# Kernel optimization log

Measured on AMD Instinct MI355X. Metric: run time of the kernel, lower is better.

Reference implementation:

```python
"""Hybrid diffusion / flow-matching backbone: one inference step over two request groups that share all weights.

Each of the DEPTH layers runs four parallel token mixers on the same adaLN-modulated input, taken from one combined input projection:
  A  2-D neighbourhood attention with a learned relative-position bias,
  B  grouped-query attention with RMS-normalised q/k and 2-D axial rotary positions,
  C  short gated convolution,
  D  multi-scale centred pooling.
Each branch is projected to D_MODEL, the branches are merged by per-channel sigmoid gates, and one output projection follows. Next comes a DeepNorm post-LayerNorm residual, then an expert-choice SwiGLU mixture of experts with a second DeepNorm post-LayerNorm residual.

Context tokens read only context tokens and are modulated by c_ctx. Latent tokens read their latent keys plus all cached context keys in one softmax and are modulated by c.

Inputs:
  x_prompt    (BATCH, SEQ, D_MODEL)          context tokens of new requests (group i)
  x_sample    (DEC_BATCH, DEC_SEQ, D_MODEL)  noisy latent tokens, grid width GRID_W (group ii)
  cache_na_k, cache_na_v    (DEC_BATCH, DEPTH, PAST_LEN, NA_HEADS, HEAD_DIM)
  cache_gqa_k, cache_gqa_v  (DEC_BATCH, DEPTH, PAST_LEN, GQA_KV_HEADS, HEAD_DIM)  (keys RMS-normalised, no position)
  c           (DEC_BATCH, D_MODEL)           conditioning vector of the latent requests
  c_ctx       (D_MODEL,)                     learned modulation vector of context tokens
  weights, each stacked with a leading DEPTH axis.

Returns the tuple
  (y_prompt    (BATCH, SEQ, D_MODEL),
   y_sample    (DEC_BATCH, DEC_SEQ, D_MODEL),
   state_na_k  (BATCH, DEPTH, SEQ, NA_HEADS, HEAD_DIM),
   state_na_v  (BATCH, DEPTH, SEQ, NA_HEADS, HEAD_DIM),
   state_gqa_k (BATCH, DEPTH, SEQ, GQA_KV_HEADS, HEAD_DIM),
   state_gqa_v (BATCH, DEPTH, SEQ, GQA_KV_HEADS, HEAD_DIM))
"""
import functools
import jax, jax.numpy as jnp
from jax import lax
import numpy as np

D_MODEL = 1024
BATCH = 32
SEQ = 256
DEPTH = 4
DEC_BATCH = 8
DEC_SEQ = 2048
PAST_LEN = 512

GRID_W = 64
HEAD_DIM = 64
NA_HEADS = 8
NA_WIN_R = 8
NA_WIN_C = 16
GQA_HEADS = 8
GQA_KV_HEADS = 2
BRANCH_W = 512
N_BRANCH = 4
CONV_K = 3
POOL_WINDOWS = (2, 4, 8, 16)
POOL_GROUPS = 4
POOL_GW = BRANCH_W // POOL_GROUPS
N_EXPERTS = 16
EXPERT_FF = 1024
EC_CAPACITY = 2
Q_BLOCK = 128
ROPE_THETA = 10000.0
LN_EPS = 1e-6
RMS_EPS = 1e-6
N_MOD = 6
ADA_INIT = 0.5
DEEPNORM_ALPHA = (2 * DEPTH) ** 0.25
DEEPNORM_BETA = (8 * DEPTH) ** -0.25
NA_W = NA_HEADS * HEAD_DIM
GQA_QW = GQA_HEADS * HEAD_DIM
GQA_KW = GQA_KV_HEADS * HEAD_DIM
IN_SIZES = (NA_W, NA_W, NA_W, GQA_QW, GQA_KW, GQA_KW, BRANCH_W, BRANCH_W, BRANCH_W, BRANCH_W, N_BRANCH * D_MODEL)
IN_OFFSETS = tuple(int(v) for v in np.cumsum(IN_SIZES)[:-1])
IN_W = int(sum(IN_SIZES))


def layer_norm(x, g, b):
    xf = x.astype(jnp.float32)
    mu = jnp.mean(xf, -1, keepdims=True)
    var = jnp.mean(jnp.square(xf - mu), -1, keepdims=True)
    return ((xf - mu) * lax.rsqrt(var + LN_EPS) * g + b).astype(x.dtype)


def rms_norm(x, g):
    xf = x.astype(jnp.float32)
    return (xf * lax.rsqrt(jnp.mean(xf * xf, -1, keepdims=True) + RMS_EPS) * g).astype(x.dtype)


def adaln(cvec, w, b):
    return jnp.einsum("bd,dk->bk", jax.nn.silu(cvec), w) + b


def modulate(x, shift, scale):
    return x * (1 + scale) + shift


def _rotate(xh, ang):
    x1, x2 = jnp.split(xh.astype(jnp.float32), 2, axis=-1)
    cos = jnp.cos(ang)[None, :, None, :]
    sin = jnp.sin(ang)[None, :, None, :]
    return jnp.concatenate([x1 * cos - x2 * sin, x1 * sin + x2 * cos], -1)


def axial_rope(x):
    """2-D axial rotary: first half of head dims rotate with row t // GRID_W, second half with column t % GRID_W."""
    L = x.shape[1]
    t = jnp.arange(L)
    n_freq = HEAD_DIM // 4
    inv = ROPE_THETA ** (-jnp.arange(n_freq, dtype=jnp.float32) / n_freq)
    ang_r = (t // GRID_W).astype(jnp.float32)[:, None] * inv
    ang_c = (t % GRID_W).astype(jnp.float32)[:, None] * inv
    xr, xc = jnp.split(x, 2, axis=-1)
    return jnp.concatenate([_rotate(xr, ang_r), _rotate(xc, ang_c)], -1).astype(x.dtype)


def blocked_attention(q, k, v):
    """Bidirectional softmax attention, queries in Q_BLOCK blocks.
    q (B, Lq, H, dh); k, v (B, Lk, G, dh) with H = G * R.  Returns (B, Lq, H * dh)."""
    B, Lq, H, dh = q.shape
    G = k.shape[2]
    R = H // G
    scale = dh ** -0.5
    nb = Lq // Q_BLOCK
    qb = q.reshape(B, nb, Q_BLOCK, G, R, dh).transpose(1, 0, 2, 3, 4, 5)

    def one_block(qi):
        s = jnp.einsum("bqgrd,bkgd->bgrqk", qi, k, preferred_element_type=jnp.float32) * scale
        p = jax.nn.softmax(s, axis=-1).astype(v.dtype)
        return jnp.einsum("bgrqk,bkgd->bqgrd", p, v)

    o = lax.map(one_block, qb)
    return o.transpose(1, 0, 2, 3, 4, 5).reshape(B, Lq, H * dh)


def neighbourhood_attention(q, k, v, kc, vc, rpb):
    """Latent 2-D neighbourhood attention plus all context keys in one softmax.
    q, k, v (B, L, H, dh) on a (L // GRID_W, GRID_W) grid; kc, vc (B, P, H, dh) context;
    rpb (H, 2*NA_WIN_R-1, 2*NA_WIN_C-1) bias over 2-D offsets (latent keys only)."""
    B, L, H, dh = q.shape
    rows = L // GRID_W
    wr = min(NA_WIN_R, rows)
    wc = NA_WIN_C
    scale = dh ** -0.5
    qg = q.reshape(B, rows, GRID_W, H, dh).transpose(1, 0, 2, 3, 4)
    kg = k.reshape(B, rows, GRID_W, H, dh)
    vg = v.reshape(B, rows, GRID_W, H, dh)
    cols = np.arange(GRID_W)
    col_start = np.clip(cols - wc // 2, 0, GRID_W - wc)
    col_idx = col_start[:, None] + np.arange(wc)[None, :]
    col_rel = col_idx - cols[:, None] + (NA_WIN_C - 1)
    row_starts = jnp.asarray(np.clip(np.arange(rows) - wr // 2, 0, rows - wr), jnp.int32)
    row_ids = jnp.arange(rows, dtype=jnp.int32)

    def one_row(args):
        qr, r, rs = args
        k_rows = lax.dynamic_slice_in_dim(kg, rs, wr, axis=1)
        v_rows = lax.dynamic_slice_in_dim(vg, rs, wr, axis=1)
        k_win = k_rows[:, :, col_idx]
        v_win = v_rows[:, :, col_idx]
        row_rel = rs + jnp.arange(wr) - r + (NA_WIN_R - 1)
        bias = rpb[:, row_rel[:, None, None], col_rel[None, :, :]]
        s_loc = jnp.einsum("bqhd,biqjhd->bhqij", qr, k_win, preferred_element_type=jnp.float32) * scale
        s_loc = s_loc + bias.transpose(0, 2, 1, 3)[None]
        s_ctx = jnp.einsum("bqhd,bphd->bhqp", qr, kc, preferred_element_type=jnp.float32) * scale
        s = jnp.concatenate([s_loc.reshape(B, H, GRID_W, wr * wc), s_ctx], axis=-1)
        p = jax.nn.softmax(s, axis=-1).astype(v.dtype)
        p_loc = p[..., : wr * wc].reshape(B, H, GRID_W, wr, wc)
        p_ctx = p[..., wr * wc:]
        return (jnp.einsum("bhqij,biqjhd->bqhd", p_loc, v_win)
                + jnp.einsum("bhqp,bphd->bqhd", p_ctx, vc))

    o = lax.map(one_row, (qg, row_ids, row_starts))
    return o.transpose(1, 0, 2, 3, 4).reshape(B, L, H * dh)


def short_conv(xb, xc, xh, w, b):
    """y = B * conv3(C * h), depthwise centred width-3 convolution over positions."""
    u = xc * xh
    y = lax.conv_general_dilated(u, w[:, None, :], window_strides=(1,),
                                 padding=[(CONV_K // 2, CONV_K // 2)],
                                 dimension_numbers=("NWC", "WIO", "NWC"),
                                 feature_group_count=BRANCH_W) + b
    return xb * y


def multiscale_pool(u, w_grp, scale):
    """Four channel groups: centred mean over 2/4/8/16 positions minus the token, per-group linear, per-channel scale."""
    B, L, _ = u.shape
    uf = u.astype(jnp.float32)
    cs = jnp.concatenate([jnp.zeros((B, 1, BRANCH_W), jnp.float32), jnp.cumsum(uf, axis=1)], axis=1)
    t = jnp.arange(L)
    outs = []
    for g, win in enumerate(POOL_WINDOWS):
        lo = jnp.clip(t - win // 2, 0, L)
        hi = jnp.clip(t + win // 2, 0, L)
        sl = slice(g * POOL_GW, (g + 1) * POOL_GW)
        csg = cs[..., sl]
        cnt = (hi - lo).astype(jnp.float32)[None, :, None]
        outs.append((csg[:, hi] - csg[:, lo]) / cnt - uf[..., sl])
    pooled = jnp.stack(outs, axis=2).astype(u.dtype)
    mixed = jnp.einsum("blgc,gcd->blgd", pooled, w_grp)
    return mixed.reshape(B, L, BRANCH_W) * scale


def merge_branches(branches, gate_logits, w_branch, w_out):
    """Project each branch to D_MODEL, merge with per-channel sigmoid gates, then one output projection."""
    B, L, _ = gate_logits.shape
    bstack = jnp.stack(branches, axis=2)
    proj = jnp.einsum("blnc,ncd->blnd", bstack, w_branch)
    gates = jax.nn.sigmoid(gate_logits.reshape(B, L, N_BRANCH, D_MODEL))
    merged = jnp.sum(gates * proj, axis=2)
    return jnp.einsum("bld,de->ble", merged, w_out)


def split_inputs(h, w_in):
    return jnp.split(jnp.einsum("bld,dk->blk", h, w_in), IN_OFFSETS, axis=-1)


def mixer_context(h, p):
    """Context path: every mixer reads context tokens only; no positions."""
    B, L, _ = h.shape
    (na_q, na_k, na_v, g_q, g_k, g_v, cv_b, cv_c, cv_h, pl_u, gate_logits) = split_inputs(h, p["w_in"])
    na_q = na_q.reshape(B, L, NA_HEADS, HEAD_DIM)
    na_k = na_k.reshape(B, L, NA_HEADS, HEAD_DIM)
    na_v = na_v.reshape(B, L, NA_HEADS, HEAD_DIM)
    o_na = blocked_attention(na_q, na_k, na_v)
    g_q = rms_norm(g_q.reshape(B, L, GQA_HEADS, HEAD_DIM), p["qn_g"])
    g_k = rms_norm(g_k.reshape(B, L, GQA_KV_HEADS, HEAD_DIM), p["kn_g"])
    g_v = g_v.reshape(B, L, GQA_KV_HEADS, HEAD_DIM)
    o_gqa = blocked_attention(g_q, g_k, g_v)
    o_conv = short_conv(cv_b, cv_c, cv_h, p["conv_w"], p["conv_b"])
    o_pool = multiscale_pool(pl_u, p["pool_w"], p["pool_scale"])
    y = merge_branches((o_na, o_gqa, o_conv, o_pool), gate_logits, p["w_branch"], p["w_out"])
    return y, (na_k, na_v, g_k, g_v)


def mixer_latent(h, p, na_kc, na_vc, gqa_kc, gqa_vc):
    """Latent path: latent tokens read latent keys (grid positions) plus all cached context keys."""
    B, L, _ = h.shape
    (na_q, na_k, na_v, g_q, g_k, g_v, cv_b, cv_c, cv_h, pl_u, gate_logits) = split_inputs(h, p["w_in"])
    o_na = neighbourhood_attention(na_q.reshape(B, L, NA_HEADS, HEAD_DIM),
                                   na_k.reshape(B, L, NA_HEADS, HEAD_DIM),
                                   na_v.reshape(B, L, NA_HEADS, HEAD_DIM),
                                   na_kc, na_vc, p["na_rpb"])
    g_q = axial_rope(rms_norm(g_q.reshape(B, L, GQA_HEADS, HEAD_DIM), p["qn_g"]))
    g_k = axial_rope(rms_norm(g_k.reshape(B, L, GQA_KV_HEADS, HEAD_DIM), p["kn_g"]))
    g_v = g_v.reshape(B, L, GQA_KV_HEADS, HEAD_DIM)
    o_gqa = blocked_attention(g_q, jnp.concatenate([g_k, gqa_kc], axis=1),
                              jnp.concatenate([g_v, gqa_vc], axis=1))
    o_conv = short_conv(cv_b, cv_c, cv_h, p["conv_w"], p["conv_b"])
    o_pool = multiscale_pool(pl_u, p["pool_w"], p["pool_scale"])
    y = merge_branches((o_na, o_gqa, o_conv, o_pool), gate_logits, p["w_branch"], p["w_out"])
    return y, None


def expert_choice_moe(x, w_router, w_gate, w_up, w_down):
    """Expert-choice routing over all tokens of x as one routed set; each expert takes its top-C tokens."""
    B, L, D = x.shape
    n = B * L
    cap = EC_CAPACITY * n // N_EXPERTS
    xt = x.reshape(n, D)
    aff = jax.nn.softmax(jnp.einsum("nd,de->ne", xt, w_router, preferred_element_type=jnp.float32), axis=-1)
    g, idx = lax.top_k(aff.T, cap)
    xs = xt[idx]
    hdn = jax.nn.silu(jnp.einsum("ecd,edf->ecf", xs, w_gate)) * jnp.einsum("ecd,edf->ecf", xs, w_up)
    ye = jnp.einsum("ecf,efd->ecd", hdn, w_down) * g[..., None].astype(x.dtype)
    y = jnp.zeros_like(xt).at[idx.reshape(-1)].add(ye.reshape(-1, D))
    return y.reshape(B, L, D)


def post_norm_layer(x, mod, mix_fn, p):
    """x <- LN(alpha*x + gate*mixer(mod(x))); x <- LN(alpha*x + gate*moe(mod(x)))."""
    shift1, scale1, gate1, shift2, scale2, gate2 = jnp.split(mod, N_MOD, axis=-1)
    y_mix, ctx = mix_fn(modulate(x, shift1, scale1))
    x = layer_norm(DEEPNORM_ALPHA * x + gate1 * y_mix, p["ln1_g"], p["ln1_b"])
    y_ff = expert_choice_moe(modulate(x, shift2, scale2), p["w_router"], p["w_gate"], p["w_up"], p["w_down"])
    x = layer_norm(DEEPNORM_ALPHA * x + gate2 * y_ff, p["ln2_g"], p["ln2_b"])
    return x, ctx


def setup_inputs(seed: int = 0) -> dict:
    key = jax.random.key(seed)
    ks = jax.random.split(key, 32)
    nrm = lambda k, s: jax.random.normal(k, s, jnp.float32)
    D = D_MODEL
    return {
        "x_prompt": nrm(ks[0], (BATCH, SEQ, D)),
        "x_sample": nrm(ks[1], (DEC_BATCH, DEC_SEQ, D)),
        "cache_na_k": nrm(ks[2], (DEC_BATCH, DEPTH, PAST_LEN, NA_HEADS, HEAD_DIM)),
        "cache_na_v": nrm(ks[3], (DEC_BATCH, DEPTH, PAST_LEN, NA_HEADS, HEAD_DIM)),
        "cache_gqa_k": nrm(ks[4], (DEC_BATCH, DEPTH, PAST_LEN, GQA_KV_HEADS, HEAD_DIM)),
        "cache_gqa_v": nrm(ks[5], (DEC_BATCH, DEPTH, PAST_LEN, GQA_KV_HEADS, HEAD_DIM)),
        "c": nrm(ks[6], (DEC_BATCH, D)),
        "c_ctx": nrm(ks[7], (D,)),
        "w_ada": nrm(ks[8], (DEPTH, D, N_MOD * D)) * (ADA_INIT * D ** -0.5),
        "b_ada": nrm(ks[9], (DEPTH, N_MOD * D)) * 0.01,
        "w_in": nrm(ks[10], (DEPTH, D, IN_W)) * D ** -0.5,
        "na_rpb": nrm(ks[11], (DEPTH, NA_HEADS, 2 * NA_WIN_R - 1, 2 * NA_WIN_C - 1)) * 0.1,
        "qn_g": 1.0 + 0.01 * nrm(ks[12], (DEPTH, HEAD_DIM)),
        "kn_g": 1.0 + 0.01 * nrm(ks[13], (DEPTH, HEAD_DIM)),
        "conv_w": nrm(ks[14], (DEPTH, CONV_K, BRANCH_W)) * CONV_K ** -0.5,
        "conv_b": nrm(ks[15], (DEPTH, BRANCH_W)) * 0.01,
        "pool_w": nrm(ks[16], (DEPTH, POOL_GROUPS, POOL_GW, POOL_GW)) * POOL_GW ** -0.5,
        "pool_scale": 1.0 + 0.01 * nrm(ks[17], (DEPTH, BRANCH_W)),
        "w_branch": nrm(ks[18], (DEPTH, N_BRANCH, BRANCH_W, D)) * BRANCH_W ** -0.5,
        "w_out": nrm(ks[19], (DEPTH, D, D)) * (DEEPNORM_BETA * D ** -0.5),
        "ln1_g": 1.0 + 0.01 * nrm(ks[20], (DEPTH, D)),
        "ln1_b": 0.01 * nrm(ks[21], (DEPTH, D)),
        "ln2_g": 1.0 + 0.01 * nrm(ks[22], (DEPTH, D)),
        "ln2_b": 0.01 * nrm(ks[23], (DEPTH, D)),
        "w_router": nrm(ks[24], (DEPTH, D, N_EXPERTS)) * D ** -0.5,
        "w_gate": nrm(ks[25], (DEPTH, N_EXPERTS, D, EXPERT_FF)) * D ** -0.5,
        "w_up": nrm(ks[26], (DEPTH, N_EXPERTS, D, EXPERT_FF)) * D ** -0.5,
        "w_down": nrm(ks[27], (DEPTH, N_EXPERTS, EXPERT_FF, D)) * (DEEPNORM_BETA * EXPERT_FF ** -0.5),
    }


def reference(x_prompt, x_sample, cache_na_k, cache_na_v, cache_gqa_k, cache_gqa_v, c, c_ctx,
              w_ada, b_ada, w_in, na_rpb, qn_g, kn_g, conv_w, conv_b, pool_w, pool_scale,
              w_branch, w_out, ln1_g, ln1_b, ln2_g, ln2_b, w_router, w_gate, w_up, w_down):
    y_p = x_prompt
    y_s = x_sample
    na_k_list, na_v_list, gqa_k_list, gqa_v_list = [], [], [], []
    for l in range(DEPTH):
        p = {"w_in": w_in[l], "na_rpb": na_rpb[l], "qn_g": qn_g[l], "kn_g": kn_g[l],
             "conv_w": conv_w[l], "conv_b": conv_b[l], "pool_w": pool_w[l], "pool_scale": pool_scale[l],
             "w_branch": w_branch[l], "w_out": w_out[l], "ln1_g": ln1_g[l], "ln1_b": ln1_b[l],
             "ln2_g": ln2_g[l], "ln2_b": ln2_b[l], "w_router": w_router[l], "w_gate": w_gate[l],
             "w_up": w_up[l], "w_down": w_down[l]}
        mod_ctx = adaln(c_ctx[None, :], w_ada[l], b_ada[l])[:, None, :]
        mod_lat = adaln(c, w_ada[l], b_ada[l])[:, None, :]
        y_p, (k_na, v_na, k_g, v_g) = post_norm_layer(y_p, mod_ctx, functools.partial(mixer_context, p=p), p)
        na_k_list.append(k_na)
        na_v_list.append(v_na)
        gqa_k_list.append(k_g)
        gqa_v_list.append(v_g)
        mix_lat = functools.partial(mixer_latent, p=p, na_kc=cache_na_k[:, l], na_vc=cache_na_v[:, l],
                                    gqa_kc=cache_gqa_k[:, l], gqa_vc=cache_gqa_v[:, l])
        y_s, _ = post_norm_layer(y_s, mod_lat, mix_lat, p)
    state_na_k = jnp.stack(na_k_list, axis=1)
    state_na_v = jnp.stack(na_v_list, axis=1)
    state_gqa_k = jnp.stack(gqa_k_list, axis=1)
    state_gqa_v = jnp.stack(gqa_v_list, axis=1)
    return (y_p, y_s, state_na_k, state_na_v, state_gqa_k, state_gqa_v)
```

## Files before the change

### kernel.hip

```cpp
#include <hip/hip_runtime.h>
#include <cstdio>
#include <cstdint>

#ifndef MK_ONE_LAUNCH
#define MK_ONE_LAUNCH 1
#endif

#define LAS __attribute__((address_space(3)))
typedef unsigned short bf16_t;
typedef short bf16x8 __attribute__((ext_vector_type(8)));
typedef float f32x4 __attribute__((ext_vector_type(4)));
typedef float f32x16 __attribute__((ext_vector_type(16)));
typedef unsigned u32x4 __attribute__((ext_vector_type(4)));
typedef unsigned u32x2 __attribute__((ext_vector_type(2)));

constexpr int D = 1024, NCTX = 8192, NLAT = 16384, NTOK = 24576, DEPTH = 4, INW = 8448;
constexpr int C_NAQ = 0, C_NAK = 512, C_NAV = 1024, C_GQ = 1536, C_GK = 2048, C_GV = 2176, C_CVB = 2304, C_CVC = 2816, C_CVH = 3328, C_PLU = 3840, C_GATE = 4352;
constexpr int BRW = 2048;
constexpr float ALPHA = 1.6817928305074290f;
constexpr float LOG2E = 1.4426950408889634f;
constexpr float C2 = 0.125f * 1.4426950408889634f;
constexpr size_t O_X = 0, O_SNAK = (size_t)NTOK * D, O_SNAV = O_SNAK + 16777216, O_SGK = O_SNAV + 16777216, O_SGV = O_SGK + 4194304, O_END = O_SGV + 4194304;
constexpr size_t MiB = 1u << 20;
constexpr size_t WS_CTL = 0, CTL_BYTES = 1 * MiB;
constexpr size_t WS_MOD = 1 * MiB;
constexpr size_t WS_ROPE = 2 * MiB - 16384;
constexpr size_t WS_AFF = 2 * MiB, WS_AFFT = WS_AFF + 1572864, WS_SLOT = WS_AFFT + 1572864, WS_IDX = WS_SLOT + 1572864;
constexpr size_t WS_WI = 8 * MiB, WS_WBR = 74 * MiB, WS_WO = 90 * MiB, WS_WGU = 98 * MiB, WS_WD = 354 * MiB;
constexpr size_t WS_CNAK = 482 * MiB, WS_CNAV = 498 * MiB, WS_CGK = 514 * MiB, WS_CGV = 518 * MiB;
constexpr size_t WS_H = 522 * MiB, WS_BIG = 570 * MiB, WS_V = WS_BIG, WS_HDN = WS_BIG + 96 * MiB, WS_YE = WS_BIG + 192 * MiB;
constexpr size_t WS_BR = 966 * MiB, WS_MRG = 1062 * MiB, WS_XB = 1110 * MiB, WS_END = 1158 * MiB;
static_assert(WS_IDX + 49152 * 4 <= WS_WI && WS_BIG + (size_t)NTOK * INW * 2 <= WS_BR, "ws map");
constexpr int CW_BAR = 4096;
constexpr int RING_BYTES = 131072, MISC_OFF = RING_BYTES + 320, LDS_BYTES = 147456;

struct Args { const float* in[28]; float* out; unsigned char* ws; int ph_lo, ph_hi; };
enum { I_XP = 0, I_XS, I_CNAK, I_CNAV, I_CGK, I_CGV, I_C, I_CCTX, I_WADA, I_BADA, I_WIN, I_RPB, I_QNG, I_KNG, I_CONVW, I_CONVB, I_POOLW, I_POOLS, I_WBR, I_WOUT, I_LN1G, I_LN1B, I_LN2G, I_LN2B, I_WR, I_WG, I_WU, I_WDN };

#define LDS_WAIT() asm volatile("s_waitcnt lgkmcnt(0)" ::: "memory")
__device__ __forceinline__ unsigned cvt_pk_bf16(float lo, float hi) { unsigned r; asm("v_cvt_pk_bf16_f32 %0, %1, %2" : "=v"(r) : "v"(lo), "v"(hi)); return r; }
typedef _Float16 h16x2 __attribute__((ext_vector_type(2)));
__device__ __forceinline__ unsigned cvt_pk_f16(float lo, float hi) { const h16x2 v = {(_Float16)lo, (_Float16)hi}; return __builtin_bit_cast(unsigned, v); }
__device__ __forceinline__ float h16lo(unsigned w) { return (float)__builtin_bit_cast(h16x2, w)[0]; }
__device__ __forceinline__ float h16hi(unsigned w) { return (float)__builtin_bit_cast(h16x2, w)[1]; }
__device__ __forceinline__ float bflo(unsigned w) { return __uint_as_float(w << 16); }
__device__ __forceinline__ float bfhi(unsigned w) { return __uint_as_float(w & 0xffff0000u); }
__device__ __forceinline__ int opaque_v(int v) { asm volatile("" : "+v"(v)); return v; }
__device__ __forceinline__ int opaque_s(int v) { v = __builtin_amdgcn_readfirstlane(v); asm volatile("" : "+s"(v)); return v; }
__device__ __forceinline__ float wave_sum(float v) {
#pragma unroll
    for (int o = 1; o < 64; o <<= 1) v += __shfl_xor(v, o);
    return v;
}
__device__ __forceinline__ float fast_exp2(float x) { return __builtin_amdgcn_exp2f(x); }
__device__ __forceinline__ float sigmoidf_(float z) { return __builtin_amdgcn_rcpf(1.0f + fast_exp2(-z * LOG2E)); }
__device__ __forceinline__ int modrow_of_tok(int tok) { return tok < NCTX ? 0 : 1 + ((tok - NCTX) >> 11); }

#define XB_TMO      128
#define XB_XCNT(j)  (256  + 64 * (j))
#define XB_XSUB(j)  (1280 + 64 * (j))
#define XB_XGEN(j)  (2304 + 64 * (j))
#define XB_TOP      3328
#define XB_TOPGEN   3392
#define XCD_BAR_WORDS 3456
#define XB_SPIN_CAP (1u << 18)
__device__ __forceinline__ unsigned xb_ld(unsigned* p)              { return __hip_atomic_load(p, __ATOMIC_RELAXED, __HIP_MEMORY_SCOPE_AGENT); }
__device__ __forceinline__ unsigned xb_add(unsigned* p, unsigned v) { return __hip_atomic_fetch_add(p, v, __ATOMIC_RELAXED, __HIP_MEMORY_SCOPE_AGENT); }
__device__ __forceinline__ unsigned xb_xcc_id() { return (unsigned)__builtin_amdgcn_s_getreg((3 << 11) | 20) & 0xFu; }
#define XB_SPIN(cond, bar) do { unsigned _sp = 0; while (cond) { __builtin_amdgcn_s_sleep(1); \
    if ((++_sp & 255u) == 0u) { if (xb_ld(&(bar)[XB_TMO])) break; if (_sp > XB_SPIN_CAP) { atomicAdd(&(bar)[XB_TMO], 1u); break; } } } } while (0)
struct XcdBarrier { unsigned* bar; unsigned x; volatile LAS unsigned* st; };
__device__ __forceinline__ XcdBarrier xcd_barrier_post(unsigned* bar, volatile LAS unsigned* st) {
    XcdBarrier b; b.bar = bar; b.x = xb_xcc_id(); b.st = st;
    if (threadIdx.x == 0) (void)xb_add(&bar[XB_XCNT(b.x)], 1u);
    return b;
}
__device__ __forceinline__ void xcd_barrier_complete(unsigned* bar, unsigned x, unsigned& nloc, unsigned& nx) {
    const unsigned G = gridDim.x * gridDim.y * gridDim.z;
    unsigned sum, cnt, mine, sp = 0u;
    for (;;) {
        sum = 0u; cnt = 0u; mine = 0u;
#pragma unroll
        for (unsigned j = 0; j < 16; ++j) { const unsigned c = xb_ld(&bar[XB_XCNT(j)]); sum += c; cnt += (c > 0u) ? 1u : 0u; mine = (j == x) ? c : mine; }
        if (sum == G) break;
        __builtin_amdgcn_s_sleep(1);
        if ((++sp & 255u) == 0u) { if (xb_ld(&bar[XB_TMO])) break; if (sp > XB_SPIN_CAP) { atomicAdd(&bar[XB_TMO], 1u); break; } }
    }
    nloc = mine > 0u ? mine : 1u; nx = cnt > 0u ? cnt : 1u;
}
__device__ __forceinline__ void xcd_barrier(const XcdBarrier& b) {
    asm volatile("s_waitcnt vmcnt(0)" ::: "memory");
    __syncthreads();
    if (threadIdx.x == 0) {
        unsigned* bar = b.bar;
        __builtin_amdgcn_s_waitcnt(0);
        unsigned nloc = b.st[0], nx = b.st[1];
        if (nloc == 0u) { xcd_barrier_complete(bar, b.x, nloc, nx); b.st[0] = nloc; b.st[1] = nx; }
        const unsigned old = xb_add(&bar[XB_XSUB(b.x)], 1u);
        const unsigned gen = old / nloc;
        if (old + 1u == (gen + 1u) * nloc) {
            __builtin_amdgcn_fence(__ATOMIC_RELEASE, "agent");
            asm volatile("s_waitcnt vmcnt(0)" ::: "memory");
            const unsigned og = xb_add(&bar[XB_TOP], 1u);
            const unsigned tg = og / nx;
            if (og + 1u == (tg + 1u) * nx) xb_add(&bar[XB_TOPGEN], 1u);
            else XB_SPIN(xb_ld(&bar[XB_TOPGEN]) == tg, bar);
            __builtin_amdgcn_fence(__ATOMIC_ACQUIRE, "agent");
            xb_add(&bar[XB_XGEN(b.x)], 1u);
            asm volatile("s_waitcnt vmcnt(0)" ::: "memory");
        } else {
            XB_SPIN(xb_ld(&bar[XB_XGEN(b.x)]) == gen, bar);
            __builtin_amdgcn_fence(__ATOMIC_ACQUIRE, "agent");
            asm volatile("s_waitcnt vmcnt(0)" ::: "memory");
        }
    }
    __syncthreads();
}

namespace pg8 {
constexpr int BM = 256, BK = 64, HALF = 128, HTB = HALF * BK * 2, STAGE_BYTES = 8 * HTB;
__device__ __forceinline__ int lds_byte(int r, int c) { const int st = (r >> 4) * 2 + (c >> 5), rr = r & 15, cc = c & 31, ob = rr * 64 + cc * 2; return st * 1024 + (ob ^ (((ob >> 9) & 1) << 5)); }
__device__ __forceinline__ void stage_rc(int b, int& R, int& C) { const int st = b / 1024, sb = b % 1024, swz = sb ^ (((sb >> 9) & 1) << 5); R = (st >> 1) * 16 + swz / 64; C = (st & 1) * 32 + (swz % 64) / 2; }
__device__ __forceinline__ int perm32(int rho) { const int n = rho >> 4, i = rho & 15; return 8 * (i >> 2) + 4 * n + (i & 3); }
__device__ __forceinline__ int xcd_remap(int L, int nwg) { const int q = nwg >> 3, r = nwg & 7, xcd = L & 7, off = L >> 3; return (xcd < r ? xcd * (q + 1) : r * (q + 1) + (xcd - r) * q) + off; }

struct GUnit { const char* A; const char* B; int pm, pn, aux, rowbase; };

template <class Epi, class Sched>
__device__ __forceinline__ void gemm_phase(LAS unsigned char* lds, const int K, const Sched& S, const Epi& E) {
    const int tid = opaque_v((int)threadIdx.x), wid = __builtin_amdgcn_readfirstlane(tid >> 6), lane = tid & 63, wr = wid >> 2, wc = wid & 3, fr = lane & 15, fq = lane >> 4;
    const int nt = K / BK;
    int sR[2], sC[2]; unsigned voffB[2];
#pragma unroll
    for (int i = 0; i < 2; ++i) { int R, C; stage_rc(tid * 16 + i * 8192, R, C); const int Rb = Epi::PERM ? ((R & ~31) + perm32(R & 31)) : R; sR[i] = R; sC[i] = C; voffB[i] = (unsigned)(Rb * K + C) * 2u; }
    const size_t kstep = (size_t)(BK * 2);
    const size_t hstep = (size_t)HALF * K * 2;
    const unsigned ldsw = (unsigned)wid * 1024u;
    const int aoff = lds_byte(wr * 64 + fr, fq * 8), boff = lds_byte(wc * 32 + fr, fq * 8);
#define PG8_SA(b, h) (((b) * 2 + (h)) * HTB)
#define PG8_SB(b, h) ((4 + (b) * 2 + (h)) * HTB)
#define PG8_STAGE(bufoff, gbase, v0, v1) do { \
        __builtin_amdgcn_global_load_lds((const unsigned*)((const char*)(gbase) + (v0)), (LAS unsigned*)(lds + (bufoff) + ldsw), 16, 0, 0); \
        __builtin_amdgcn_global_load_lds((const unsigned*)((const char*)(gbase) + (v1)), (LAS unsigned*)(lds + (bufoff) + ldsw + 8192), 16, 0, 0); } while (0)
#define PG8_STAGE_B(bufoff, gbase) PG8_STAGE(bufoff, gbase, voffB[0], voffB[1])
#define PG8_LDA(dst, b, h) do { _Pragma("unroll") for (int m = 0; m < 4; ++m) _Pragma("unroll") for (int k = 0; k < 2; ++k) dst[m][k] = *(const LAS bf16x8*)(lds + PG8_SA(b, h) + aoff + m * 2048 + k * 1024); } while (0)
#define PG8_LDB(dst, b, h) do { _Pragma("unroll") for (int n = 0; n < 2; ++n) _Pragma("unroll") for (int k = 0; k < 2; ++k) dst[n][k] = *(const LAS bf16x8*)(lds + PG8_SB(b, h) + boff + n * 2048 + k * 1024); } while (0)
#define PG8_MMA(ai, bj, At, Bt) do { __builtin_amdgcn_s_setprio(1); _Pragma("unroll") for (int m = 0; m < 4; ++m) _Pragma("unroll") for (int n = 0; n < 2; ++n) _Pragma("unroll") for (int k = 0; k < 2; ++k) \
        acc[ai][bj][m][n] = __builtin_amdgcn_mfma_f32_16x16x32_bf16(Bt[n][k], At[m][k], acc[ai][bj][m][n], 0, 0, 0); __builtin_amdgcn_s_setprio(0); } while (0)
#define PG8_WAIT_V(n) asm volatile("s_waitcnt vmcnt(" #n ")" ::: "memory")
#define PG8_WAIT_L(n) asm volatile("s_waitcnt lgkmcnt(" #n ")" ::: "memory")
#define PG8_BAR __builtin_amdgcn_s_barrier()
#define PG8_SCHED __builtin_amdgcn_sched_barrier(0)
    GUnit cur, nxt; int ui = 0;
    if (!S.next(0, cur)) return;
    f32x4 acc[2][2][4][2];
#pragma unroll
    for (int a = 0; a < 2; ++a)
#pragma unroll
        for (int b = 0; b < 2; ++b)
#pragma unroll
            for (int m = 0; m < 4; ++m)
#pragma unroll
                for (int n = 0; n < 2; ++n) acc[a][b][m][n] = (f32x4){0.f, 0.f, 0.f, 0.f};
    bf16x8 At[4][2], B0[2][2], B1[2][2];
    unsigned vA00, vA01, vA10, vA11, vN00 = 0, vN01 = 0, vN10 = 0, vN11 = 0;
    vA00 = S.a_off(cur, sR[0], sC[0]); vA01 = S.a_off(cur, sR[1], sC[1]);
    if constexpr (Sched::GATHER) { vA10 = S.a_off(cur, HALF + sR[0], sC[0]); vA11 = S.a_off(cur, HALF + sR[1], sC[1]); } else { vA10 = vA00; vA11 = vA01; }
    const size_t hA = Sched::GATHER ? (size_t)0 : S.a_hstep();
    const char* cA = cur.A; const char* cB = cur.B;
    PG8_STAGE_B(PG8_SB(0, 0), cB); PG8_STAGE_B(PG8_SB(0, 1), cB + hstep); PG8_STAGE(PG8_SA(0, 0), cA, vA00, vA01); PG8_STAGE(PG8_SA(0, 1), cA + hA, vA10, vA11);
    if (wr == 1) PG8_BAR;
    PG8_WAIT_V(2); PG8_BAR;
    PG8_STAGE_B(PG8_SB(1, 0), cB + kstep); PG8_STAGE(PG8_SA(1, 0), cA + kstep, vA00, vA01); PG8_STAGE_B(PG8_SB(1, 1), cB + hstep + kstep);
    PG8_WAIT_V(6); PG8_BAR;
    for (;;) {
        const bool has_next = S.next(ui + 1, nxt);
        const char* nA = has_next ? nxt.A : cA; const char* nB = has_next ? nxt.B : cB;
        if constexpr (Sched::GATHER) { vN00 = vA00; vN01 = vA01; vN10 = vA10; vN11 = vA11;
            if (has_next) { vN00 = S.a_off(nxt, sR[0], sC[0]); vN01 = S.a_off(nxt, sR[1], sC[1]); vN10 = S.a_off(nxt, HALF + sR[0], sC[0]); vN11 = S.a_off(nxt, HALF + sR[1], sC[1]); } }
        for (int t = 0; t < nt; t += 2) {
            const bool last = (t == nt - 2);
            const char* a1 = cA + (size_t)(t + 1) * kstep;
            const char* a2 = last ? nA : cA + (size_t)(t + 2) * kstep; const char* b2 = last ? nB : cB + (size_t)(t + 2) * kstep;
            const char* a3 = a2 + kstep; const char* b3 = b2 + kstep;
            PG8_LDB(B0, 0, 0); PG8_LDB(B1, 0, 1); PG8_SCHED; PG8_LDA(At, 0, 0); PG8_STAGE(PG8_SA(1, 1), a1 + hA, vA10, vA11);
            if constexpr (Sched::GATHER) { if (last) { vA00 = vN00; vA01 = vN01; vA10 = vN10; vA11 = vN11; } }
            PG8_WAIT_V(8); PG8_WAIT_L(0); PG8_BAR; PG8_MMA(0, 0, At, B0); PG8_MMA(0, 1, At, B1); PG8_BAR; PG8_SCHED;
            PG8_LDA(At, 0, 1); PG8_STAGE_B(PG8_SB(0, 0), b2); PG8_STAGE_B(PG8_SB(0, 1), b2 + hstep); PG8_STAGE(PG8_SA(0, 0), a2, vA00, vA01);
            PG8_WAIT_V(8); PG8_WAIT_L(0); PG8_BAR; PG8_MMA(1, 0, At, B0); PG8_MMA(1, 1, At, B1); PG8_BAR; PG8_SCHED;
            PG8_LDB(B0, 1, 0); PG8_LDB(B1, 1, 1); PG8_SCHED; PG8_LDA(At, 1, 0); PG8_STAGE(PG8_SA(0, 1), a2 + hA, vA10, vA11);
            PG8_WAIT_V(8); PG8_WAIT_L(0); PG8_BAR; PG8_MMA(0, 0, At, B0); PG8_MMA(0, 1, At, B1); PG8_BAR; PG8_SCHED;
            PG8_LDA(At, 1, 1); PG8_STAGE_B(PG8_SB(1, 0), b3); PG8_STAGE_B(PG8_SB(1, 1), b3 + hstep); PG8_STAGE(PG8_SA(1, 0), a3, vA00, vA01);
            PG8_WAIT_V(8); PG8_WAIT_L(0); PG8_BAR; PG8_MMA(1, 0, At, B0); PG8_MMA(1, 1, At, B1); PG8_BAR; PG8_SCHED;
        }
        if (wr == 0) PG8_BAR;
        const bool reset = E(acc, cur, wr, wc, fr, fq);
        if (!has_next) break;
        if (reset) {
#pragma unroll
            for (int a = 0; a < 2; ++a)
#pragma unroll
                for (int b = 0; b < 2; ++b)
#pragma unroll
                    for (int m = 0; m < 4; ++m)
#pragma unroll
                        for (int n = 0; n < 2; ++n) acc[a][b][m][n] = (f32x4){0.f, 0.f, 0.f, 0.f};
        }
        cur = nxt; cA = nA; cB = nB; ++ui;
        if (wr == 1) PG8_BAR;
    }
    PG8_WAIT_V(0);
    PG8_BAR;
#undef PG8_SA
#undef PG8_SB
#undef PG8_STAGE
#undef PG8_STAGE_B
#undef PG8_LDA
#undef PG8_LDB
#undef PG8_MMA
#undef PG8_WAIT_V
#undef PG8_WAIT_L
#undef PG8_BAR
#undef PG8_SCHED
}

struct SchedLin {
    static constexpr bool GATHER = false;
    int G, c, nM, nN, nsub; const char* A; const char* B; int lda, K; size_t asub, bsub;
    __device__ __forceinline__ size_t a_hstep() const { return (size_t)HALF * lda * 2; }
    __device__ __forceinline__ bool next(int i, GUnit& u) const {
        const int j = i / nsub, nb = i - j * nsub; const int L = j * G + c; const int nwg = nM * nN; if (L >= nwg) return false;
        const int wg = xcd_remap(L, nwg), nig = 8 * nN, gid = wg / nig, fm = gid * 8, rem = wg - gid * nig, gsz = (nM - fm) < 8 ? (nM - fm) : 8;
        u.pm = fm + rem % gsz; u.pn = rem / gsz; u.aux = nb; u.rowbase = u.pm * BM;
        u.A = A + (size_t)u.pm * BM * lda * 2 + nb * asub; u.B = B + (size_t)u.pn * BM * K * 2 + nb * bsub; return true;
    }
    __device__ __forceinline__ unsigned a_off(const GUnit&, int row, int col) const { return (unsigned)(row * lda + col) * 2u; }
};
struct SchedGU {
    static constexpr bool GATHER = true;
    int G, c; const char* H; const char* W; const int* idx;
    __device__ __forceinline__ size_t a_hstep() const { return 0; }
    __device__ __forceinline__ bool next(int i, GUnit& u) const {
        const int L = i * G + c; if (L >= 1536) return false;
        const int wg = xcd_remap(L, 1536); int e, pm, pn, lb;
        if (wg < 1024) { e = wg >> 6; const int r = wg & 63; pm = r & 7; pn = r >> 3; lb = 16384 + e * 2048; }
        else { const int w2 = wg - 1024; e = w2 >> 5; const int r = w2 & 31; pm = r & 3; pn = r >> 2; lb = e * 1024; }
        u.pm = pm; u.pn = pn; u.aux = e; u.rowbase = lb + pm * BM; u.A = H; u.B = W + ((size_t)e * 2048 + (size_t)pn * BM) * 1024 * 2; return true;
    }
    __device__ __forceinline__ unsigned a_off(const GUnit& u, int row, int col) const { return (unsigned)(idx[u.rowbase + row] * 1024 + col) * 2u; }
};
struct SchedDown {
    static constexpr bool GATHER = false;
    int G, c; const char* A; const char* W;
    __device__ __forceinline__ size_t a_hstep() const { return (size_t)HALF * 1024 * 2; }
    __device__ __forceinline__ bool next(int i, GUnit& u) const {
        const int L = i * G + c; if (L >= 768) return false;
        const int wg = xcd_remap(L, 768); const int pm = wg >> 2, pn = wg & 3; const int e = pm < 64 ? (pm >> 2) : ((pm - 64) >> 3);
        u.pm = pm; u.pn = pn; u.aux = e; u.rowbase = pm * BM; u.A = A + (size_t)pm * BM * 1024 * 2; u.B = W + ((size_t)e * 1024 + (size_t)pn * BM) * 1024 * 2; return true;
    }
    __device__ __forceinline__ unsigned a_off(const GUnit&, int row, int col) const { return (unsigned)(row * 1024 + col) * 2u; }
};

struct EpiWin {
    static constexpr bool PERM = true; bf16_t* BIG; float* out; int layer;
    __device__ __forceinline__ bool operator()(f32x4 (&acc)[2][2][4][2], const GUnit& u, int wr, int wc, int fr, int fq) const {
        const int pm = u.pm, pn = u.pn; const bool gate = pn >= 17;
#pragma unroll
        for (int bj = 0; bj < 2; ++bj) {
            const int col = pn * BM + bj * HALF + wc * 32 + 8 * fq;
            float* sp = nullptr; int spitch = 0, scol = 0;
            if (pm < 32) {
                if (col >= C_NAK && col < C_NAV) { sp = out + O_SNAK; spitch = 512; scol = col - C_NAK; }
                else if (col >= C_NAV && col < C_GQ) { sp = out + O_SNAV; spitch = 512; scol = col - C_NAV; }
                else if (col >= C_GV && col < C_CVB) { sp = out + O_SGV; spitch = 128; scol = col - C_GV; }
            }
#pragma unroll
            for (int ai = 0; ai < 2; ++ai)
#pragma unroll
                for (int m = 0; m < 4; ++m) {
                    const int t = ai * HALF + wr * 64 + m * 16 + fr; const size_t row = (size_t)pm * BM + t;
                    f32x4 v0 = acc[ai][bj][m][0], v1 = acc[ai][bj][m][1];
                    if (gate) {
#pragma unroll
                        for (int j = 0; j < 4; ++j) { v0[j] = fmaxf(sigmoidf_(v0[j]), 1e-30f); v1[j] = fmaxf(sigmoidf_(v1[j]), 1e-30f); }
                    }
                    u32x4 w; w.x = cvt_pk_bf16(v0[0], v0[1]); w.y = cvt_pk_bf16(v0[2], v0[3]); w.z = cvt_pk_bf16(v1[0], v1[1]); w.w = cvt_pk_bf16(v1[2], v1[3]);
                    *(u32x4*)(BIG + row * INW + col) = w;
                    if (sp) { float* o = sp + ((size_t)(pm * 4 + layer) * 256 + t) * spitch + scol; *(f32x4*)o = v0; *(f32x4*)(o + 4) = v1; }
                }
        }
        return true;
    }
};
struct EpiBranch {
    static constexpr bool PERM = true; const bf16_t* BIG; bf16_t* MRG;
    __device__ __forceinline__ bool operator()(f32x4 (&acc)[2][2][4][2], const GUnit& u, int wr, int wc, int fr, int fq) const {
        const int nb = u.aux; const bool last = nb == 3; const int dofs = last ? 0 : 1024;
#pragma unroll
        for (int ai = 0; ai < 2; ++ai) {
            const size_t row0 = (size_t)u.pm * BM + ai * HALF + wr * 64 + fr; const int col0 = u.pn * BM + wc * 32 + 8 * fq;
            const bf16_t* gp = BIG + row0 * INW + C_GATE + nb * 1024 + col0;
#pragma unroll
            for (int bj = 0; bj < 2; ++bj) {
                u32x4 g0[4], g1[4];
#pragma unroll
                for (int m = 0; m < 4; ++m) { g0[m] = *(const u32x4*)(gp + (size_t)m * 16 * INW + bj * HALF); g1[m] = *(const u32x4*)(gp + (size_t)m * 16 * INW + bj * HALF + dofs); }
#pragma unroll
                for (int m = 0; m < 4; ++m) {
                    const u32x4 a = g0[m], b = g1[m];
                    float s[8] = {bflo(a.x), bfhi(a.x), bflo(a.y), bfhi(a.y), bflo(a.z), bfhi(a.z), bflo(a.w), bfhi(a.w)};
                    const float d[8] = {bflo(b.x), bfhi(b.x), bflo(b.y), bfhi(b.y), bflo(b.z), bfhi(b.z), bflo(b.w), bfhi(b.w)};
#pragma unroll
                    for (int j = 0; j < 8; ++j) s[j] = last ? s[j] : s[j] * __builtin_amdgcn_rcpf(d[j]);
                    f32x4 v0 = acc[ai][bj][m][0], v1 = acc[ai][bj][m][1];
#pragma unroll
                    for (int j = 0; j < 4; ++j) { v0[j] *= s[j]; v1[j] *= s[4 + j]; }
                    acc[ai][bj][m][0] = v0; acc[ai][bj][m][1] = v1;
                    if (last) { u32x4 w; w.x = cvt_pk_bf16(v0[0], v0[1]); w.y = cvt_pk_bf16(v0[2], v0[3]); w.z = cvt_pk_bf16(v1[0], v1[1]); w.w = cvt_pk_bf16(v1[2], v1[3]);
                        *(u32x4*)(MRG + (row0 + m * 16) * D + col0 + bj * HALF) = w; }
                }
                asm volatile("" ::: "memory");
            }
        }
        return last;
    }
};
struct EpiWout {
    static constexpr bool PERM = true; const bf16_t* x; const float* mod; bf16_t* V;
    __device__ __forceinline__ bool operator()(f32x4 (&acc)[2][2][4][2], const GUnit& u, int wr, int wc, int fr, int fq) const {
        const int mr = u.pm < 32 ? 0 : 1 + ((u.pm - 32) >> 3); const float* g1 = mod + mr * 6144 + 2048;
#pragma unroll
        for (int bj = 0; bj < 2; ++bj) {
            const int col = u.pn * BM + bj * HALF + wc * 32 + 8 * fq; const f32x4 gv0 = *(const f32x4*)(g1 + col), gv1 = *(const f32x4*)(g1 + col + 4);
            const size_t off0 = ((size_t)u.pm * BM + wr * 64 + fr) * D + col;
#pragma unroll
            for (int ai = 0; ai < 2; ++ai) {
                u32x4 xv[4];
#pragma unroll
                for (int m = 0; m < 4; ++m) xv[m] = *(const u32x4*)(x + off0 + (size_t)(ai * HALF + m * 16) * D);
#pragma unroll
                for (int m = 0; m < 4; ++m) { const u32x4 a = xv[m]; const f32x4 x0 = {h16lo(a.x), h16hi(a.x), h16lo(a.y), h16hi(a.y)}, x1 = {h16lo(a.z), h16hi(a.z), h16lo(a.w), h16hi(a.w)};
                    const f32x4 v0 = ALPHA * x0 + gv0 * acc[ai][bj][m][0], v1 = ALPHA * x1 + gv1 * acc[ai][bj][m][1];
                    u32x4 w; w.x = cvt_pk_f16(v0[0], v0[1]); w.y = cvt_pk_f16(v0[2], v0[3]); w.z = cvt_pk_f16(v1[0], v1[1]); w.w = cvt_pk_f16(v1[2], v1[3]);
                    *(u32x4*)(V + off0 + (size_t)(ai * HALF + m * 16) * D) = w; }
                asm volatile("" ::: "memory");
            }
        }
        return true;
    }
};
struct EpiGU {
    static constexpr bool PERM = true; bf16_t* HDN;
    __device__ __forceinline__ bool operator()(f32x4 (&acc)[2][2][4][2], const GUnit& u, int wr, int wc, int fr, int fq) const {
#pragma unroll
        for (int ai = 0; ai < 2; ++ai)
#pragma unroll
            for (int m = 0; m < 4; ++m) { const size_t row = (size_t)u.rowbase + ai * HALF + wr * 64 + m * 16 + fr; float h[8];
#pragma unroll
                for (int n = 0; n < 2; ++n)
#pragma unroll
                    for (int j = 0; j < 4; ++j) { const float g = acc[ai][0][m][n][j], up = acc[ai][1][m][n][j]; h[4 * n + j] = g * sigmoidf_(g) * up; }
                u32x4 w; w.x = cvt_pk_bf16(h[0], h[1]); w.y = cvt_pk_bf16(h[2], h[3]); w.z = cvt_pk_bf16(h[4], h[5]); w.w = cvt_pk_bf16(h[6], h[7]);
                *(u32x4*)(HDN + row * 1024 + u.pn * HALF + wc * 32 + 8 * fq) = w; }
        return true;
    }
};
struct EpiDown {
    static constexpr bool PERM = true; bf16_t* YE;
    __device__ __forceinline__ bool operator()(f32x4 (&acc)[2][2][4][2], const GUnit& u, int wr, int wc, int fr, int fq) const {
#pragma unroll
        for (int ai = 0; ai < 2; ++ai)
#pragma unroll
            for (int m = 0; m < 4; ++m) { const size_t row = (size_t)u.rowbase + ai * HALF + wr * 64 + m * 16 + fr;
#pragma unroll
                for (int bj = 0; bj < 2; ++bj) { const f32x4 v0 = acc[ai][bj][m][0], v1 = acc[ai][bj][m][1];
                    u32x4 w; w.x = cvt_pk_bf16(v0[0], v0[1]); w.y = cvt_pk_bf16(v0[2], v0[3]); w.z = cvt_pk_bf16(v1[0], v1[1]); w.w = cvt_pk_bf16(v1[2], v1[3]);
                    *(u32x4*)(YE + row * 1024 + u.pn * BM + bj * HALF + wc * 32 + 8 * fq) = w; } }
        return true;
    }
};
}

struct AUnit { int opitch; const bf16_t* q; bf16_t* o; const bf16_t* k0; const bf16_t* v0; const bf16_t* k1; const bf16_t* v1; int pitch0, pitch1, nt0, nt1, na, qrow0, krow0; const float* rpb; };
constexpr int KP = 72;
constexpr int VPB = 192;
constexpr int ATT_KBUF = 64 * KP * 2, ATT_VBUF = 64 * VPB, ATT_K = 0, ATT_V = 2 * ATT_KBUF, ATT_RPB = ATT_V + 2 * ATT_VBUF;
typedef short v4i16_t __attribute__((ext_vector_type(4)));
__device__ __forceinline__ u32x2 vtr(const LAS unsigned char* p) { return __builtin_bit_cast(u32x2, __builtin_amdgcn_ds_read_tr16_b64_v4i16((LAS v4i16_t*)p)); }

template <int VAR, bool NA> __device__ __forceinline__ void attn_unit(LAS unsigned char* lds, const AUnit& u) {
    const int tid = opaque_v((int)threadIdx.x), lane = tid & 63, r32 = lane & 31, hh = lane >> 5; const int wid = __builtin_amdgcn_readfirstlane(tid >> 6);
    LAS float* rpbS = (LAS float*)(lds + ATT_RPB);
    bf16x8 qf[4];
    { const bf16_t* qp = u.q + (size_t)(wid * 32 + r32) * INW + hh * 8;
#pragma unroll
      for (int ks = 0; ks < 4; ++ks) qf[ks] = *(const bf16x8*)(qp + ks * 16); }
    if (NA) for (int i = tid; i < 465; i += 512) rpbS[i] = u.rpb[i];
    asm volatile("" :: "v"(qf[0]), "v"(qf[1]), "v"(qf[2]), "v"(qf[3]));
    const int skey = tid >> 3, sch = tid & 7, NT = u.nt0 + u.nt1;
    u32x4 kA, vA, kB, vB;
#define ATT_LOAD(t, KR, VR) do { if (VAR & 4) break; const bf16_t *kp_, *vp_; if ((t) < u.nt0) { const size_t o_ = (size_t)((t) * 64 + skey) * u.pitch0 + sch * 8; kp_ = u.k0 + o_; vp_ = u.v0 + o_; } \
        else { const size_t o_ = (size_t)(((t) - u.nt0) * 64 + skey) * u.pitch1 + sch * 8; kp_ = u.k1 + o_; vp_ = u.v1 + o_; } KR = *(const u32x4*)kp_; VR = *(const u32x4*)vp_; } while (0)
#define ATT_WRITE(b, KR, VR) do { if (VAR & 4) break; *(LAS u32x4*)(lds + ATT_K + (b) * ATT_KBUF + skey * (KP * 2) + sch * 16) = KR; *(LAS u32x4*)(lds + ATT_V + (b) * ATT_VBUF + skey * VPB + sch * 16) = VR; } while (0)
#define ATT_SYNC() do { asm volatile("s_waitcnt lgkmcnt(0)" ::: "memory"); if (!(VAR & 16)) __builtin_amdgcn_s_barrier(); asm volatile("" ::: "memory"); } while (0)
    ATT_LOAD(0, kA, vA); if (NT > 1) ATT_LOAD(1, kB, vB);
    ATT_WRITE(0, kA, vA);
    ATT_SYNC();
    float mrun = -1e30f, lrun = 0.f; f32x16 o0 = {}, o1 = {};
    const int qr = u.qrow0 + (wid >> 1), qc = 32 * (wid & 1) + r32;
    const int rs = min(max(qr - 4, 0), 24), cs = min(max(qc - 8, 0), 48);
    const int vtoff = (4 * hh + ((lane & 15) >> 2)) * VPB + (16 * ((lane >> 4) & 1) + 4 * (lane & 3)) * 2;
#define ATT_COMPUTE(t) do { \
        const bool local = NA && (t) < u.nt0; const int krow = u.krow0 + (t); \
        const bool active = !local || (krow >= rs && krow < rs + 8); \
        if (active) { \
            const LAS unsigned char* Kb = lds + ATT_K + ((t) & 1) * ATT_KBUF; const LAS unsigned char* Vb = lds + ATT_V + ((t) & 1) * ATT_VBUF + vtoff; \
            f32x16 p0 = {}, p1 = {}; \
            _Pragma("unroll") for (int ks = 0; ks < 4; ++ks) { \
                const bf16x8 a0 = *(const LAS bf16x8*)(Kb + r32 * (KP * 2) + (ks * 16 + hh * 8) * 2); \
                const bf16x8 a1 = *(const LAS bf16x8*)(Kb + (32 + r32) * (KP * 2) + (ks * 16 + hh * 8) * 2); \
                if (VAR & 8) { p0[ks] += __builtin_bit_cast(f32x4, a0)[0]; p1[ks] += __builtin_bit_cast(f32x4, a1)[1]; } else { \
                p0 = __builtin_amdgcn_mfma_f32_32x32x16_bf16(a0, qf[ks], p0, 0, 0, 0); \
                p1 = __builtin_amdgcn_mfma_f32_32x32x16_bf16(a1, qf[ks], p1, 0, 0, 0); } } \
            if (!(VAR & 2)) { float rsum; \
              if (local) { \
                const LAS float* br = rpbS + (krow - qr + 7) * 31 + (15 - qc); \
                _Pragma("unroll") for (int i = 0; i < 16; ++i) { const int kc = (i & 3) + 8 * (i >> 2) + 4 * hh; \
                    { const bool ok = kc >= cs && kc < cs + 16; const float b = ok ? br[kc] : 0.f; p0[i] = ok ? p0[i] * C2 + b * LOG2E : -INFINITY; } \
                    { const int kc1 = kc + 32; const bool ok = kc1 >= cs && kc1 < cs + 16; const float b = ok ? br[kc1] : 0.f; p1[i] = ok ? p1[i] * C2 + b * LOG2E : -INFINITY; } } \
                float mt = __builtin_fmaxf(p0[0], p1[0]); \
                _Pragma("unroll") for (int i = 1; i < 16; ++i) mt = __builtin_fmaxf(__builtin_fmaxf(mt, p0[i]), p1[i]); \
                mt = fmaxf(mt, __shfl_xor(mt, 32)); \
                if (__any(mt > mrun + 8.0f)) { const float mn = fmaxf(mrun, mt), al = fast_exp2(mrun - mn); mrun = mn; lrun *= al; \
                    _Pragma("unroll") for (int i = 0; i < 16; ++i) { o0[i] *= al; o1[i] *= al; } } \
                _Pragma("unroll") for (int i = 0; i < 16; ++i) { p0[i] = fast_exp2(p0[i] - mrun); p1[i] = fast_exp2(p1[i] - mrun); } \
              } else { \
                float mt = __builtin_fmaxf(p0[0], p1[0]); \
                _Pragma("unroll") for (int i = 1; i < 16; ++i) mt = __builtin_fmaxf(__builtin_fmaxf(mt, p0[i]), p1[i]); \
                mt = fmaxf(mt, __shfl_xor(mt, 32)) * C2; \
                if (__any(mt > mrun + 8.0f)) {                   \
                    const float mn = fmaxf(mrun, mt), al = fast_exp2(mrun - mn); mrun = mn; lrun *= al; \
                    _Pragma("unroll") for (int i = 0; i < 16; ++i) { o0[i] *= al; o1[i] *= al; } } \
                const float nm = -mrun; \
                _Pragma("unroll") for (int i = 0; i < 16; ++i) { p0[i] = fast_exp2(__builtin_fmaf(p0[i], C2, nm)); p1[i] = fast_exp2(__builtin_fmaf(p1[i], C2, nm)); } \
              } \
              { typedef float f32x2_ __attribute__((ext_vector_type(2))); f32x2_ sa = {p0[0], p0[1]}, sb = {p1[0], p1[1]}; \
                _Pragma("unroll") for (int i = 2; i < 16; i += 2) { sa += (f32x2_){p0[i], p0[i + 1]}; sb += (f32x2_){p1[i], p1[i + 1]}; } \
                sa += sb; rsum = sa[0] + sa[1]; } \
              lrun += rsum; } \
            bf16x8 pf[4]; \
            _Pragma("unroll") for (int s = 0; s < 2; ++s) { \
                u32x4 w; w.x = cvt_pk_bf16(p0[8 * s + 0], p0[8 * s + 1]); w.y = cvt_pk_bf16(p0[8 * s + 2], p0[8 * s + 3]); w.z = cvt_pk_bf16(p0[8 * s + 4], p0[8 * s + 5]); w.w = cvt_pk_bf16(p0[8 * s + 6], p0[8 * s + 7]); \
                pf[s] = __builtin_bit_cast(bf16x8, w); \
                u32x4 x; x.x = cvt_pk_bf16(p1[8 * s + 0], p1[8 * s + 1]); x.y = cvt_pk_bf16(p1[8 * s + 2], p1[8 * s + 3]); x.z = cvt_pk_bf16(p1[8 * s + 4], p1[8 * s + 5]); x.w = cvt_pk_bf16(p1[8 * s + 6], p1[8 * s + 7]); \
                pf[2 + s] = __builtin_bit_cast(bf16x8, x); } \
            _Pragma("unroll") for (int s = 0; s < 4; ++s) { \
                const LAS unsigned char* vp = Vb + 16 * s * VPB; \
                { const u32x2 lo = vtr(vp), hi = vtr(vp + 8 * VPB); const u32x4 w = {lo.x, lo.y, hi.x, hi.y}; \
                  if (VAR & 8) o0[s] += __builtin_bit_cast(f32x4, w)[0] * __builtin_bit_cast(f32x4, pf[s])[1]; else o0 = __builtin_amdgcn_mfma_f32_32x32x16_bf16(__builtin_bit_cast(bf16x8, w), pf[s], o0, 0, 0, 0); } \
                { const u32x2 lo = vtr(vp + 64), hi = vtr(vp + 8 * VPB + 64); const u32x4 w = {lo.x, lo.y, hi.x, hi.y}; \
                  if (VAR & 8) o1[s] += __builtin_bit_cast(f32x4, w)[2] * __builtin_bit_cast(f32x4, pf[s])[3]; else o1 = __builtin_amdgcn_mfma_f32_32x32x16_bf16(__builtin_bit_cast(bf16x8, w), pf[s], o1, 0, 0, 0); } } \
        } } while (0)
    for (int t = 0; t < NT; t += 2) {
        if (t + 2 < NT) ATT_LOAD(t + 2, kA, vA);
        ATT_COMPUTE(t);
        if (t + 1 < NT) ATT_WRITE(1, kB, vB);
        ATT_SYNC();
        if (t + 1 >= NT) break;
        if (t + 3 < NT) ATT_LOAD(t + 3, kB, vB);
        ATT_COMPUTE(t + 1);
        if (t + 2 < NT) ATT_WRITE(0, kA, vA);
        ATT_SYNC();
    }
    const float ltot = lrun + __shfl_xor(lrun, 32), inv = 1.0f / ltot;
    bf16_t* op = u.o + (size_t)(wid * 32 + r32) * u.opitch + 4 * hh;
#pragma unroll
    for (int g = 0; g < 4; ++g) {
        u32x2 w; w.x = cvt_pk_bf16(o0[4 * g] * inv, o0[4 * g + 1] * inv); w.y = cvt_pk_bf16(o0[4 * g + 2] * inv, o0[4 * g + 3] * inv); *(u32x2*)(op + 8 * g) = w;
        u32x2 x; x.x = cvt_pk_bf16(o1[4 * g] * inv, o1[4 * g + 1] * inv); x.y = cvt_pk_bf16(o1[4 * g + 2] * inv, o1[4 * g + 3] * inv); *(u32x2*)(op + 32 + 8 * g) = x;
    }
#undef ATT_LOAD
#undef ATT_WRITE
#undef ATT_SYNC
#undef ATT_COMPUTE
}

template <int VAR> __device__ __forceinline__ void ph_attention(const Args& a, int l, LAS unsigned char* lds, int G, int bx) {
    const bf16_t* BIG = (const bf16_t*)(a.ws + WS_BIG); bf16_t* BR = VAR ? (bf16_t*)(a.ws + WS_H) : (bf16_t*)(a.ws + WS_BR); const int BRW_ = VAR ? 1024 : BRW;
    for (int i = 0;; ++i) {
        const int au = i * G + bx; if (au >= 1536) break;
        AUnit u; u.k1 = nullptr; u.v1 = nullptr; u.pitch1 = 0; u.nt1 = 0; u.na = 0; u.qrow0 = 0; u.krow0 = 0; u.rpb = nullptr; u.pitch0 = INW;
        if (au < 512) {
            const int b = au >> 6, h = (au >> 3) & 7, qb = au & 7; const size_t rq = (size_t)NCTX + b * 2048 + qb * 256, rk = (size_t)NCTX + b * 2048;
            u.q = BIG + rq * INW + C_GQ + h * 64; u.o = BR + rq * BRW_ + 512 + h * 64;
            u.k0 = BIG + rk * INW + C_GK + (h >> 2) * 64; u.v0 = BIG + rk * INW + C_GV + (h >> 2) * 64; u.nt0 = 32;
            const size_t co = (size_t)((b * 4 + l) * 512) * 128 + (h >> 2) * 64;
            u.k1 = (const bf16_t*)(a.ws + WS_CGK) + co; u.v1 = (const bf16_t*)(a.ws + WS_CGV) + co; u.pitch1 = 128; u.nt1 = 8;
        } else if (au < 1024) {
            const int a2 = au - 512, b = a2 >> 6, h = (a2 >> 3) & 7, rq4 = a2 & 7; const size_t rq = (size_t)NCTX + b * 2048 + rq4 * 256;
            u.q = BIG + rq * INW + C_NAQ + h * 64; u.o = BR + rq * BRW_ + h * 64;
            u.qrow0 = 4 * rq4; u.krow0 = min(max(4 * rq4 - 4, 0), 24); const int kend = min(max(4 * rq4 - 1, 0), 24) + 8; u.nt0 = kend - u.krow0;
            const size_t rk = (size_t)NCTX + b * 2048 + u.krow0 * 64;
            u.k0 = BIG + rk * INW + C_NAK + h * 64; u.v0 = BIG + rk * INW + C_NAV + h * 64;
            const size_t co = (size_t)((b * 4 + l) * 512) * 512 + h * 64;
            u.k1 = (const bf16_t*)(a.ws + WS_CNAK) + co; u.v1 = (const bf16_t*)(a.ws + WS_CNAV) + co; u.pitch1 = 512; u.nt1 = 8;
            u.na = 1; u.rpb = a.in[I_RPB] + (size_t)(l * 8 + h) * 465;
        } else {
            const int a3 = au - 1024, kind = a3 >> 8, b = (a3 & 255) >> 3, h = a3 & 7; const size_t rq = (size_t)b * 256;
            if (kind == 0) { u.q = BIG + rq * INW + C_NAQ + h * 64; u.k0 = BIG + rq * INW + C_NAK + h * 64; u.v0 = BIG + rq * INW + C_NAV + h * 64; u.o = BR + rq * BRW_ + h * 64; }
            else { u.q = BIG + rq * INW + C_GQ + h * 64; u.k0 = BIG + rq * INW + C_GK + (h >> 2) * 64; u.v0 = BIG + rq * INW + C_GV + (h >> 2) * 64; u.o = BR + rq * BRW_ + 512 + h * 64; }
            u.nt0 = 4;
        }
        u.opitch = BRW_; if (u.na) attn_unit<VAR, true>(lds, u); else attn_unit<VAR, false>(lds, u);
    }
}

__device__ __forceinline__ void transpose_item(const float* W, int K, int N, bf16_t* WT, int mode, LAS float* scr, int item, int lane) {
    const int nblk = N >> 5, kb = item / nblk, nb = item - kb * nblk, k0 = kb << 6, n0 = nb << 5;
#pragma unroll 8
    for (int i = 0; i < 32; ++i) { const int kk = 2 * i + (lane >> 5); scr[kk * 33 + (lane & 31)] = W[(size_t)(k0 + kk) * N + n0 + (lane & 31)]; }
    LDS_WAIT();
    const int c = lane & 7;
#pragma unroll
    for (int j = 0; j < 4; ++j) { const int n = (lane >> 3) + 8 * j, nn = n0 + n; const int orow = mode == 0 ? nn : (((nn >> 7) << 8) + (nn & 127) + (mode == 2 ? 128 : 0));
        const LAS float* s = scr + (8 * c) * 33 + n;
        u32x4 o; o.x = cvt_pk_bf16(s[0 * 33], s[1 * 33]); o.y = cvt_pk_bf16(s[2 * 33], s[3 * 33]); o.z = cvt_pk_bf16(s[4 * 33], s[5 * 33]); o.w = cvt_pk_bf16(s[6 * 33], s[7 * 33]);
        *(u32x4*)(WT + (size_t)orow * K + k0 + 8 * c) = o; }
    LDS_WAIT();
}
constexpr int NI_WIN = 16 * 264, NI_BR = 3 * 256, NI_WO = 512, NI_E = 16 * 512, LAYER_ITEMS = NI_WIN + NI_BR + NI_WO + 3 * NI_E;
constexpr int NT_ITEMS = DEPTH * LAYER_ITEMS, NF_ITEMS = 1024, NC_ITEMS = 40960, P0_ITEMS = NT_ITEMS + NF_ITEMS + NC_ITEMS;

__device__ __forceinline__ void ph_prologue(const Args& a, LAS unsigned char* lds, int G, int bx, int tid, int wave, int lane) {
    { const int gt = bx * 512 + tid;
      if (gt < 1024) { const int pos = gt >> 4, f = gt & 15; const double invd = exp10(-(double)f * 0.25);
          const float ang = (float)pos * (float)invd; const double x = (double)ang;
          const double k = rint(x * 0.15915494309189535); const double r = fma(-k, 6.283185307179586, x) - k * 2.4492935982947064e-16;
          const double r2 = r * r; double ts = r, ss = r, tc = 1.0, sc = 1.0;
          for (int q = 1; q <= 14; ++q) { ts *= -r2 / (double)((2 * q) * (2 * q + 1)); ss += ts; tc *= -r2 / (double)((2 * q - 1) * (2 * q)); sc += tc; }
          float* rt = (float*)(a.ws + WS_ROPE); rt[2 * gt] = (float)sc; rt[2 * gt + 1] = (float)ss; } }
    if (bx < 384) {
        LAS float* sil = (LAS float*)lds; LAS float* part = (LAS float*)(lds + 36864);
        for (int i = tid; i < 9 * 1024; i += 512) { const int r = i >> 10, d = i & 1023; const float cv = r == 0 ? a.in[I_CCTX][d] : a.in[I_C][(r - 1) * 1024 + d]; sil[i] = cv * sigmoidf_(cv); }
        __syncthreads();
        for (int it = bx; it < 384; it += G) { const int l = it / 96, cg = it - l * 96;
            float acc[9];
#pragma unroll
            for (int r = 0; r < 9; ++r) acc[r] = 0.f;
            const float* wp = a.in[I_WADA] + ((size_t)l * 1024 + wave * 128) * 6144 + cg * 64 + lane;
#pragma unroll 8
            for (int d = 0; d < 128; ++d) { const float wv = wp[(size_t)d * 6144];
#pragma unroll
                for (int r = 0; r < 9; ++r) acc[r] += sil[r * 1024 + wave * 128 + d] * wv; }
#pragma unroll
            for (int r = 0; r < 9; ++r) part[(wave * 9 + r) * 64 + lane] = acc[r];
            __syncthreads();
            for (int i = tid; i < 576; i += 512) { const int r = i >> 6, col = i & 63; float s = a.in[I_BADA][l * 6144 + cg * 64 + col];
#pragma unroll
                for (int w = 0; w < 8; ++w) s += part[(w * 9 + r) * 64 + col];
                ((float*)(a.ws + WS_MOD))[(size_t)(l * 9 + r) * 6144 + cg * 64 + col] = s; }
            __syncthreads();
        }
    }
    __syncthreads();
    LAS float* scr = (LAS float*)(lds + wave * 16384);
    const int gw = bx * 8 + wave, NGW = G * 8;
    for (int it = gw; it < P0_ITEMS; it += NGW) {
        if (it < NT_ITEMS) {
            const int l = it / LAYER_ITEMS; int r = it - l * LAYER_ITEMS;
            if (r < NI_WIN) { transpose_item(a.in[I_WIN] + (size_t)l * 1024 * INW, 1024, INW, (bf16_t*)(a.ws + WS_WI) + (size_t)l * INW * 1024, 0, scr, r, lane); continue; } r -= NI_WIN;
            if (r < NI_BR) { const int n = r >> 8; transpose_item(a.in[I_WBR] + (size_t)(l * 4 + n) * 512 * 1024, 512, 1024, (bf16_t*)(a.ws + WS_WBR) + (size_t)(l * 4 + n) * 1024 * 512, 0, scr, r & 255, lane); continue; } r -= NI_BR;
            if (r < NI_WO) { transpose_item(a.in[I_WOUT] + (size_t)l * 1024 * 1024, 1024, 1024, (bf16_t*)(a.ws + WS_WO) + (size_t)l * 1024 * 1024, 0, scr, r, lane); continue; } r -= NI_WO;
            const int which = r / NI_E; r -= which * NI_E; const int e = r >> 9; r &= 511; const size_t le = (size_t)(l * 16 + e);
            if (which == 0) transpose_item(a.in[I_WG] + le * 1048576, 1024, 1024, (bf16_t*)(a.ws + WS_WGU) + le * 2097152, 1, scr, r, lane);
            else if (which == 1) transpose_item(a.in[I_WU] + le * 1048576, 1024, 1024, (bf16_t*)(a.ws + WS_WGU) + le * 2097152, 2, scr, r, lane);
            else transpose_item(a.in[I_WDN] + le * 1048576, 1024, 1024, (bf16_t*)(a.ws + WS_WD) + le * 1048576, 0, scr, r, lane);
        } else if (it < NT_ITEMS + NF_ITEMS) {
            const int r = it - NT_ITEMS, l = r >> 8, g = (r >> 6) & 3, cb = (r >> 4) & 3, db = r & 15, c0 = cb * 32, d0 = db * 64;
            const float* pw = a.in[I_POOLW] + ((size_t)(l * 4 + g) * 128 + c0) * 128;
#pragma unroll 8
            for (int q = 0; q < 64; ++q) scr[lane + 64 * q] = pw[lane + 64 * q];
            LDS_WAIT();
            float acc[32];
#pragma unroll
            for (int ci = 0; ci < 32; ++ci) acc[ci] = 0.f;
            const float* wb = a.in[I_WBR] + ((size_t)(l * 4 + 3) * 512 + g * 128) * 1024 + d0 + lane; const float* ps = a.in[I_POOLS] + l * 512 + g * 128;
            for (int j = 0; j < 128; ++j) { const float wv = wb[(size_t)j * 1024] * ps[j];
#pragma unroll
                for (int ci = 0; ci < 32; ++ci) acc[ci] += scr[ci * 128 + j] * wv; }
            bf16_t* o = (bf16_t*)(a.ws + WS_WBR) + ((size_t)(l * 4 + 3) * 1024 + d0 + lane) * 512 + g * 128 + c0;
#pragma unroll
            for (int q = 0; q < 4; ++q) { u32x4 w; w.x = cvt_pk_bf16(acc[8 * q], acc[8 * q + 1]); w.y = cvt_pk_bf16(acc[8 * q + 2], acc[8 * q + 3]); w.z = cvt_pk_bf16(acc[8 * q + 4], acc[8 * q + 5]); w.w = cvt_pk_bf16(acc[8 * q + 6], acc[8 * q + 7]);
                *(u32x4*)(o + 8 * q) = w; }
            LDS_WAIT();
        } else {
            int r = it - NT_ITEMS - NF_ITEMS; const float* src; bf16_t* dst;
            if (r < 16384) { src = a.in[I_CNAK]; dst = (bf16_t*)(a.ws + WS_CNAK); }
            else if (r < 32768) { r -= 16384; src = a.in[I_CNAV]; dst = (bf16_t*)(a.ws + WS_CNAV); }
            else if (r < 36864) { r -= 32768; src = a.in[I_CGK]; dst = (bf16_t*)(a.ws + WS_CGK); }
            else { r -= 36864; src = a.in[I_CGV]; dst = (bf16_t*)(a.ws + WS_CGV); }
            const size_t e0 = (size_t)r * 512 + lane * 8; const f32x4 x0 = *(const f32x4*)(src + e0), x1 = *(const f32x4*)(src + e0 + 4);
            u32x4 w; w.x = cvt_pk_bf16(x0[0], x0[1]); w.y = cvt_pk_bf16(x0[2], x0[3]); w.z = cvt_pk_bf16(x1[0], x1[1]); w.w = cvt_pk_bf16(x1[2], x1[3]);
            *(u32x4*)(dst + e0) = w;
        }
    }
}

__device__ __forceinline__ float sum16(float v) { v += __shfl_xor(v, 1); v += __shfl_xor(v, 2); v += __shfl_xor(v, 4); v += __shfl_xor(v, 8); return v; }
__device__ __forceinline__ float sum32(float v) { v = sum16(v); v += __shfl_xor(v, 16); return v; }
__device__ __forceinline__ void ph_x(const Args& a, int l, int gw, int NGW, int lane) {
    const float* mod = (const float*)(a.ws + WS_MOD); bf16_t* H = (bf16_t*)(a.ws + WS_H);
    const int* slot = (const int*)(a.ws + WS_SLOT); const float* aff = (const float*)(a.ws + WS_AFF); const bf16_t* YE = (const bf16_t*)(a.ws + WS_YE);
    const int s = lane & 31, r = lane >> 5;
    for (int t0 = gw * 2; t0 < NTOK; t0 += NGW * 2) {
        const int tok = t0 + r, mr = modrow_of_tok(tok); float* xo = a.out + (size_t)tok * D + 8 * s; bf16_t* xb = (bf16_t*)(a.ws + WS_XB) + (size_t)tok * D + 8 * s; f32x4 x[8];
        if (l == 0) { const float* xi = (tok < NCTX ? a.in[I_XP] + (size_t)tok * D : a.in[I_XS] + (size_t)(tok - NCTX) * D) + 8 * s;
#pragma unroll
            for (int c = 0; c < 4; ++c) { x[2 * c] = *(const f32x4*)(xi + 256 * c); x[2 * c + 1] = *(const f32x4*)(xi + 256 * c + 4); }
        } else {
#pragma unroll
            for (int c = 0; c < 4; ++c) { const u32x4 w = *(const u32x4*)(xb + 256 * c); x[2 * c] = (f32x4){h16lo(w.x), h16hi(w.x), h16lo(w.y), h16hi(w.y)}; x[2 * c + 1] = (f32x4){h16lo(w.z), h16hi(w.z), h16lo(w.w), h16hi(w.w)}; }
            f32x4 acc[8];
#pragma unroll
            for (int j = 0; j < 8; ++j) acc[j] = (f32x4){0.f, 0.f, 0.f, 0.f};
            int sl = -1; float af = 0.f; if (s < 16) { sl = slot[tok * 16 + s]; af = aff[tok * 16 + s]; }
            unsigned m = (unsigned)(__ballot(sl >= 0) >> (32 * r)) & 0xffffu;
            const int ebase = tok < NCTX ? 0 : 16384, ecap = tok < NCTX ? 1024 : 2048;
            while (__any(m != 0u)) {
                const bool valid = m != 0u; const int e = valid ? __builtin_ctz(m) : 0; m &= m - 1u;
                const int si = __shfl(sl, (lane & 32) + e); const float g = valid ? __shfl(af, (lane & 32) + e) : 0.f;
                const bf16_t* yr = YE + (size_t)(ebase + e * ecap + (valid ? si : 0)) * D + 8 * s;
#pragma unroll
                for (int c = 0; c < 4; ++c) { const u32x4 w = *(const u32x4*)(yr + 256 * c);
                    acc[2 * c][0] += g * bflo(w.x); acc[2 * c][1] += g * bfhi(w.x); acc[2 * c][2] += g * bflo(w.y); acc[2 * c][3] += g * bfhi(w.y);
                    acc[2 * c + 1][0] += g * bflo(w.z); acc[2 * c + 1][1] += g * bfhi(w.z); acc[2 * c + 1][2] += g * bflo(w.w); acc[2 * c + 1][3] += g * bfhi(w.w); }
            }
            const float* mp = mod + (size_t)((l - 1) * 9 + mr) * 6144 + 5 * 1024 + 8 * s; float s1 = 0.f;
#pragma unroll
            for (int c = 0; c < 4; ++c)
#pragma unroll
                for (int h = 0; h < 2; ++h) { const int j = 2 * c + h; const f32x4 g2 = *(const f32x4*)(mp + 256 * c + 4 * h); x[j] = ALPHA * x[j] + g2 * acc[j]; s1 += (x[j][0] + x[j][1]) + (x[j][2] + x[j][3]); }
            const float mean = sum32(s1) * (1.f / D); float s2 = 0.f;
#pragma unroll
            for (int j = 0; j < 8; ++j) { x[j] = x[j] - mean; s2 += (x[j][0] * x[j][0] + x[j][1] * x[j][1]) + (x[j][2] * x[j][2] + x[j][3] * x[j][3]); }
            const float rstd = 1.0f / sqrtf(sum32(s2) * (1.f / D) + 1e-6f);
            const float* gp = a.in[I_LN2G] + (l - 1) * 1024 + 8 * s; const float* bp = a.in[I_LN2B] + (l - 1) * 1024 + 8 * s;
#pragma unroll
            for (int c = 0; c < 4; ++c)
#pragma unroll
                for (int h = 0; h < 2; ++h) { const int j = 2 * c + h; x[j] = x[j] * rstd * *(const f32x4*)(gp + 256 * c + 4 * h) + *(const f32x4*)(bp + 256 * c + 4 * h); }
        }
        if (l == DEPTH) {
#pragma unroll
            for (int c = 0; c < 4; ++c) { *(f32x4*)(xo + 256 * c) = x[2 * c]; *(f32x4*)(xo + 256 * c + 4) = x[2 * c + 1]; } }
        else {
#pragma unroll
            for (int c = 0; c < 4; ++c) { u32x4 w; w.x = cvt_pk_f16(x[2 * c][0], x[2 * c][1]); w.y = cvt_pk_f16(x[2 * c][2], x[2 * c][3]); w.z = cvt_pk_f16(x[2 * c + 1][0], x[2 * c + 1][1]); w.w = cvt_pk_f16(x[2 * c + 1][2], x[2 * c + 1][3]); *(u32x4*)(xb + 256 * c) = w; } }
        if (l < DEPTH) { const float* mp = mod + (size_t)(l * 9 + mr) * 6144 + 8 * s; bf16_t* ho = H + (size_t)tok * D + 8 * s;
#pragma unroll
            for (int c = 0; c < 4; ++c) { f32x4 h0, h1;
                { const f32x4 sh = *(const f32x4*)(mp + 256 * c), sc = *(const f32x4*)(mp + 1024 + 256 * c); h0 = x[2 * c] * (1.0f + sc) + sh; }
                { const f32x4 sh = *(const f32x4*)(mp + 256 * c + 4), sc = *(const f32x4*)(mp + 1024 + 256 * c + 4); h1 = x[2 * c + 1] * (1.0f + sc) + sh; }
                u32x4 w; w.x = cvt_pk_bf16(h0[0], h0[1]); w.y = cvt_pk_bf16(h0[2], h0[3]); w.z = cvt_pk_bf16(h1[0], h1[1]); w.w = cvt_pk_bf16(h1[2], h1[3]); *(u32x4*)(ho + 256 * c) = w; } }
    }
}

__device__ __forceinline__ void ph_thin(const Args& a, int l, int gw, int NGW, int lane) {
    bf16_t* BIG = (bf16_t*)(a.ws + WS_BIG); bf16_t* BR = (bf16_t*)(a.ws + WS_BR); const float* rope = (const float*)(a.ws + WS_ROPE);
    const int sub = lane & 7, quarter = sub >> 1, c0 = 8 * lane;
    for (int q = gw; q < NTOK / 4; q += NGW) {
        const int tok0 = 4 * q; const bool lat = tok0 >= NCTX; const int t0 = lat ? ((tok0 - NCTX) & 2047) : (tok0 & 255), L = lat ? 2048 : 256;
        bf16_t* row0 = BIG + (size_t)tok0 * INW;
#pragma unroll
        for (int pass = 0; pass < 2; ++pass) {
            if (pass == 1 && lane >= 16) break;
            const float* gp = (pass == 0 ? a.in[I_QNG] : a.in[I_KNG]) + l * 64 + 8 * sub; float gw8[8];
#pragma unroll
            for (int i = 0; i < 8; ++i) gw8[i] = gp[i];
            u32x4 w[4];
#pragma unroll
            for (int k = 0; k < 4; ++k) w[k] = *(const u32x4*)(row0 + (size_t)k * INW + (pass == 0 ? C_GQ : C_GK) + 8 * lane);
#pragma unroll
            for (int k = 0; k < 4; ++k) { const int t = t0 + k; const int pos = quarter < 2 ? (t >> 6) : (t & 63);
                float x[8] = {bflo(w[k].x), bfhi(w[k].x), bflo(w[k].y), bfhi(w[k].y), bflo(w[k].z), bfhi(w[k].z), bflo(w[k].w), bfhi(w[k].w)};
                float ss = 0.f;
#pragma unroll
                for (int i = 0; i < 8; ++i) ss += x[i] * x[i];
                ss += __shfl_xor(ss, 1); ss += __shfl_xor(ss, 2); ss += __shfl_xor(ss, 4);
                const float rn = 1.0f / sqrtf(ss * (1.f / 64.f) + 1e-6f);
#pragma unroll
                for (int i = 0; i < 8; ++i) x[i] = x[i] * rn * gw8[i];
                if (lat) { const float* rp = rope + (pos * 16 + (sub & 1) * 8) * 2;
#pragma unroll
                    for (int i = 0; i < 8; ++i) { const float pr = __shfl_xor(x[i], 2); const float cs = rp[2 * i], sn = rp[2 * i + 1];
                        x[i] = (quarter & 1) ? (pr * sn + x[i] * cs) : (x[i] * cs - pr * sn); } }
                u32x4 o; o.x = cvt_pk_bf16(x[0], x[1]); o.y = cvt_pk_bf16(x[2], x[3]); o.z = cvt_pk_bf16(x[4], x[5]); o.w = cvt_pk_bf16(x[6], x[7]);
                *(u32x4*)(row0 + (size_t)k * INW + (pass == 0 ? C_GQ : C_GK) + 8 * lane) = o;
                if (pass == 1 && !lat) { float* so = a.out + O_SGK + ((size_t)((tok0 >> 8) * 4 + l) * 256 + t) * 128 + 8 * lane; *(f32x4*)so = (f32x4){x[0], x[1], x[2], x[3]}; *(f32x4*)(so + 4) = (f32x4){x[4], x[5], x[6], x[7]}; } }
        }
        { float u[6][8];
#pragma unroll
          for (int rr = 0; rr < 6; ++rr) { const int tt = t0 - 1 + rr;
              if (tt >= 0 && tt < L) { const bf16_t* p = row0 + (ptrdiff_t)(rr - 1) * INW; const u32x4 cw = *(const u32x4*)(p + C_CVC + c0), hw = *(const u32x4*)(p + C_CVH + c0);
                  u[rr][0] = bflo(cw.x) * bflo(hw.x); u[rr][1] = bfhi(cw.x) * bfhi(hw.x); u[rr][2] = bflo(cw.y) * bflo(hw.y); u[rr][3] = bfhi(cw.y) * bfhi(hw.y);
                  u[rr][4] = bflo(cw.z) * bflo(hw.z); u[rr][5] = bfhi(cw.z) * bfhi(hw.z); u[rr][6] = bflo(cw.w) * bflo(hw.w); u[rr][7] = bfhi(cw.w) * bfhi(hw.w); }
              else {
#pragma unroll
                  for (int i = 0; i < 8; ++i) u[rr][i] = 0.f; } }
          const float* cb = a.in[I_CONVB] + l * 512 + c0; const float* wk = a.in[I_CONVW] + (size_t)l * 3 * 512 + c0; float w0[8], w1[8], w2[8], bb[8];
#pragma unroll
          for (int i = 0; i < 8; ++i) { w0[i] = wk[i]; w1[i] = wk[512 + i]; w2[i] = wk[1024 + i]; bb[i] = cb[i]; }
#pragma unroll
          for (int k = 0; k < 4; ++k) { const u32x4 bw = *(const u32x4*)(row0 + (size_t)k * INW + C_CVB + c0); float y[8];
#pragma unroll
              for (int i = 0; i < 8; ++i) y[i] = bb[i] + w0[i] * u[k][i] + w1[i] * u[k + 1][i] + w2[i] * u[k + 2][i];
              u32x4 o; o.x = cvt_pk_bf16(bflo(bw.x) * y[0], bfhi(bw.x) * y[1]); o.y = cvt_pk_bf16(bflo(bw.y) * y[2], bfhi(bw.y) * y[3]); o.z = cvt_pk_bf16(bflo(bw.z) * y[4], bfhi(bw.z) * y[5]); o.w = cvt_pk_bf16(bflo(bw.w) * y[6], bfhi(bw.w) * y[7]);
              *(u32x4*)(BR + (size_t)(tok0 + k) * BRW + 1024 + c0) = o; } }
        { const int half = 1 << (lane >> 4); float sm[4][8], own[4][8];
#pragma unroll
          for (int k = 0; k < 4; ++k)
#pragma unroll
              for (int i = 0; i < 8; ++i) { sm[k][i] = 0.f; own[k][i] = 0.f; }
          for (int rr = t0 - half; rr < t0 + 3 + half; ++rr) { if (rr < 0 || rr >= L) continue;
              const u32x4 w = *(const u32x4*)(row0 + (ptrdiff_t)(rr - t0) * INW + C_PLU + c0);
              const float v[8] = {bflo(w.x), bfhi(w.x), bflo(w.y), bfhi(w.y), bflo(w.z), bfhi(w.z), bflo(w.w), bfhi(w.w)};
#pragma unroll
              for (int k = 0; k < 4; ++k) { const bool in = rr >= t0 + k - half && rr < t0 + k + half; const bool me = rr == t0 + k;
#pragma unroll
                  for (int i = 0; i < 8; ++i) { sm[k][i] += in ? v[i] : 0.f; own[k][i] = me ? v[i] : own[k][i]; } } }
#pragma unroll
          for (int k = 0; k < 4; ++k) { const int t = t0 + k; const float ic = 1.0f / (float)(min(t + half, L) - max(t - half, 0));
              u32x4 o; o.x = cvt_pk_bf16(sm[k][0] * ic - own[k][0], sm[k][1] * ic - own[k][1]); o.y = cvt_pk_bf16(sm[k][2] * ic - own[k][2], sm[k][3] * ic - own[k][3]);
              o.z = cvt_pk_bf16(sm[k][4] * ic - own[k][4], sm[k][5] * ic - own[k][5]); o.w = cvt_pk_bf16(sm[k][6] * ic - own[k][6], sm[k][7] * ic - own[k][7]);
              *(u32x4*)(BR + (size_t)(tok0 + k) * BRW + 1536 + c0) = o; } }
    }
}

__device__ __forceinline__ void ph_ln1(const Args& a, int l, LAS unsigned char* lds, int tid, int gw, int NGW, int lane) {
    LAS float* wrT = (LAS float*)lds;
    { const float* src = a.in[I_WR] + (size_t)l * 1024 * 16; for (int i = tid; i < 16384; i += 512) wrT[(i & 15) * 1024 + (i >> 4)] = src[i]; }
    __syncthreads();
    const float* mod = (const float*)(a.ws + WS_MOD); const bf16_t* V = (const bf16_t*)(a.ws + WS_V); bf16_t* H = (bf16_t*)(a.ws + WS_H);
    float* aff = (float*)(a.ws + WS_AFF); float* afft = (float*)(a.ws + WS_AFFT);
    const int s = lane & 15, r = lane >> 4;
    const float* gp = a.in[I_LN1G] + l * 1024 + 8 * s; const float* bp = a.in[I_LN1B] + l * 1024 + 8 * s;
    for (int t0 = gw * 4; t0 < NTOK; t0 += NGW * 4) {
        const int tok = t0 + r; const float* mp = mod + (size_t)(l * 9 + modrow_of_tok(tok)) * 6144 + 8 * s; const bf16_t* vr = V + (size_t)tok * D + 8 * s;
        bf16_t* xo = (bf16_t*)(a.ws + WS_XB) + (size_t)tok * D + 8 * s; bf16_t* ho = H + (size_t)tok * D + 8 * s;
        f32x4 v[16]; float s1 = 0.f;
#pragma unroll
        for (int c = 0; c < 8; ++c) { const u32x4 w = *(const u32x4*)(vr + 128 * c); v[2 * c] = (f32x4){h16lo(w.x), h16hi(w.x), h16lo(w.y), h16hi(w.y)}; v[2 * c + 1] = (f32x4){h16lo(w.z), h16hi(w.z), h16lo(w.w), h16hi(w.w)}; }
#pragma unroll
        for (int j = 0; j < 16; ++j) s1 += (v[j][0] + v[j][1]) + (v[j][2] + v[j][3]);
        const float mean = sum16(s1) * (1.f / D); float s2 = 0.f;
#pragma unroll
        for (int j = 0; j < 16; ++j) { v[j] = v[j] - mean; s2 += (v[j][0] * v[j][0] + v[j][1] * v[j][1]) + (v[j][2] * v[j][2] + v[j][3] * v[j][3]); }
        const float rstd = 1.0f / sqrtf(sum16(s2) * (1.f / D) + 1e-6f);
        float p[16];
#pragma unroll
        for (int e = 0; e < 16; ++e) p[e] = 0.f;
#pragma unroll
        for (int c = 0; c < 8; ++c) { f32x4 hh[2], xx[2];
#pragma unroll
            for (int h = 0; h < 2; ++h) { const int o = 128 * c + 4 * h; const f32x4 x1 = v[2 * c + h] * rstd * *(const f32x4*)(gp + o) + *(const f32x4*)(bp + o); xx[h] = x1;
                hh[h] = x1 * (1.0f + *(const f32x4*)(mp + 4 * 1024 + o)) + *(const f32x4*)(mp + 3 * 1024 + o); }
            { u32x4 w; w.x = cvt_pk_f16(xx[0][0], xx[0][1]); w.y = cvt_pk_f16(xx[0][2], xx[0][3]); w.z = cvt_pk_f16(xx[1][0], xx[1][1]); w.w = cvt_pk_f16(xx[1][2], xx[1][3]); *(u32x4*)(xo + 128 * c) = w; }
            u32x4 w; w.x = cvt_pk_bf16(hh[0][0], hh[0][1]); w.y = cvt_pk_bf16(hh[0][2], hh[0][3]); w.z = cvt_pk_bf16(hh[1][0], hh[1][1]); w.w = cvt_pk_bf16(hh[1][2], hh[1][3]); *(u32x4*)(ho + 128 * c) = w;
#pragma unroll
            for (int e = 0; e < 16; ++e) { const f32x4 w0 = *(const LAS f32x4*)(wrT + e * 1024 + 128 * c + 8 * s), w1 = *(const LAS f32x4*)(wrT + e * 1024 + 128 * c + 8 * s + 4);
                p[e] += (hh[0][0] * w0[0] + hh[0][1] * w0[1]) + (hh[0][2] * w0[2] + hh[0][3] * w0[3]) + (hh[1][0] * w1[0] + hh[1][1] * w1[1]) + (hh[1][2] * w1[2] + hh[1][3] * w1[3]); } }
        float mx = -1e30f;
#pragma unroll
        for (int e = 0; e < 16; ++e) { p[e] = sum16(p[e]); mx = fmaxf(mx, p[e]); }
        float den = 0.f;
#pragma unroll
        for (int e = 0; e < 16; ++e) { p[e] = expf(p[e] - mx); den += p[e]; }
        float mine = 0.f;
#pragma unroll
        for (int e = 0; e < 16; ++e) mine = (s == e) ? p[e] / den : mine;
        aff[tok * 16 + s] = mine; afft[(size_t)s * NTOK + tok] = mine;
    }
}

__device__ __forceinline__ int block_excl_scan(int v, LAS int* sc, int tid, int& total) {
    const int lane = tid & 63, w = tid >> 6; int inc = v;
#pragma unroll
    for (int o = 1; o < 64; o <<= 1) { const int t = __shfl_up(inc, o); if (lane >= o) inc += t; }
    if (lane == 63) sc[w] = inc;
    __syncthreads();
    int off = 0, tot = 0;
#pragma unroll
    for (int i = 0; i < 8; ++i) { const int s = sc[i]; off += (i < w) ? s : 0; tot += s; }
    __syncthreads();
    total = tot; return off + inc - v;
}
__device__ __forceinline__ void ph_topk(const Args& a, LAS unsigned char* lds, int G, int bx, int tid) {
    LAS unsigned* keys = (LAS unsigned*)lds; LAS unsigned* hist = keys + 16384; LAS int* sc = (LAS int*)(hist + 256); LAS unsigned* bc = (LAS unsigned*)(sc + 16);
    const float* afft = (const float*)(a.ws + WS_AFFT); int* slot = (int*)(a.ws + WS_SLOT); int* idx = (int*)(a.ws + WS_IDX);
    const int lane = tid & 63;
    for (int prob = bx; prob < 32; prob += G) {
        const bool lat = prob >= 16; const int e = prob & 15, n = lat ? NLAT : NCTX, cap = n >> 3, tbase = lat ? NCTX : 0, lbase = lat ? 16384 + e * 2048 : e * 1024;
        for (int i = tid; i < n; i += 512) keys[i] = __float_as_uint(afft[(size_t)e * NTOK + tbase + i]);
        unsigned prefix = 0u, mask = 0u; int krem = cap;
        for (int pass = 3; pass >= 0; --pass) { const int shift = 8 * pass;
            if (tid < 256) hist[tid] = 0u;
            __syncthreads();
            for (int i = tid; i < n; i += 512) { const unsigned k = keys[i]; if ((k & mask) == prefix) atomicAdd((unsigned*)&hist[(k >> shift) & 255u], 1u); }
            __syncthreads();
            if (tid < 64) { unsigned h[4]; unsigned s = 0u;
#pragma unroll
                for (int b = 0; b < 4; ++b) { h[b] = hist[4 * lane + b]; s += h[b]; }
                unsigned suf = s;
#pragma unroll
                for (int o = 1; o < 64; o <<= 1) { const unsigned t = __shfl_down(suf, o); if (lane + o < 64) suf += t; }
                unsigned cum = suf - s;
#pragma unroll
                for (int b = 3; b >= 0; --b) { const unsigned c = h[b]; if (cum < (unsigned)krem && cum + c >= (unsigned)krem) { bc[0] = prefix | ((unsigned)(4 * lane + b) << shift); bc[1] = (unsigned)krem - cum; } cum += c; } }
            __syncthreads();
            prefix = bc[0]; krem = (int)bc[1]; mask |= 255u << shift;
            __syncthreads();
        }
        const unsigned T = prefix; const int C = n >> 9, i0 = tid * C; int ceq = 0;
        for (int i = 0; i < C; ++i) ceq += (keys[i0 + i] == T) ? 1 : 0;
        int tot; int er = block_excl_scan(ceq, sc, tid, tot); int csel = 0; { int e2 = er;
            for (int i = 0; i < C; ++i) { const unsigned k = keys[i0 + i]; const bool sel = k > T || (k == T && e2 < krem); e2 += (k == T) ? 1 : 0; csel += sel ? 1 : 0; } }
        int so = block_excl_scan(csel, sc, tid, tot);
        for (int i = 0; i < C; ++i) { const unsigned k = keys[i0 + i]; const bool sel = k > T || (k == T && er < krem); er += (k == T) ? 1 : 0;
            const int tok = tbase + i0 + i; slot[tok * 16 + e] = sel ? so : -1; if (sel) { idx[lbase + so] = tok; ++so; } }
        __syncthreads();
    }
}

__device__ __forceinline__ Args load_args() {
#if defined(__HIP_DEVICE_COMPILE__)
    const __attribute__((address_space(4))) unsigned char* p = (const __attribute__((address_space(4))) unsigned char*)__builtin_amdgcn_kernarg_segment_ptr(); asm volatile("" : "+s"(p));
    return *(const __attribute__((address_space(4))) Args*)p;
#else
    return Args{};
#endif
}
#define PH_VIEW() const Args a = load_args(); const int tid = opaque_v((int)threadIdx.x), lane = tid & 63, wave = __builtin_amdgcn_readfirstlane(tid >> 6); \
    const int G = opaque_s((int)gridDim.x), bx = opaque_s((int)blockIdx.x), gw = bx * 8 + wave, NGW = G * 8; LAS unsigned char* lds = (LAS unsigned char*)smem; (void)lane; (void)wave; (void)gw; (void)NGW; (void)lds; (void)tid
constexpr int N_PHASES = 2 + 10 * DEPTH;
#ifndef PH_MASK
#define PH_MASK 0xFFFF
#endif
#define PHON(j) (((PH_MASK) >> (j)) & 1)
#ifndef ATT_SHADOW
#define ATT_SHADOW 0
#endif
#ifndef REP_MASK
#define REP_MASK 0
#endif
#define NREP(j) (1 + (((REP_MASK) >> (j)) & 1))
__global__ void __launch_bounds__(512, 2) mk_fwd(Args a_) {
    extern __shared__ __attribute__((aligned(16))) unsigned char smem[];
    { volatile LAS unsigned* MISC = (volatile LAS unsigned*)((LAS unsigned char*)smem + MISC_OFF);
      if (threadIdx.x < 32) MISC[threadIdx.x] = 0u;
      __syncthreads();
      (void)xcd_barrier_post((unsigned*)(a_.ws + WS_CTL) + CW_BAR, MISC + 8); }
    const int lo = a_.ph_lo, hi = a_.ph_hi;
#define IN(k) (lo <= (k) && (k) < hi)
#define SEAM(k) do { if (IN(k) && IN((k) + 1)) { const Args sa = load_args(); XcdBarrier b; b.bar = (unsigned*)(sa.ws + WS_CTL) + CW_BAR; b.x = xb_xcc_id(); b.st = (volatile LAS unsigned*)((LAS unsigned char*)smem + MISC_OFF) + 8; xcd_barrier(b); } } while (0)
#define SEAMF() do { const Args sa = load_args(); XcdBarrier b; b.bar = (unsigned*)(sa.ws + WS_CTL) + CW_BAR; b.x = xb_xcc_id(); b.st = (volatile LAS unsigned*)((LAS unsigned char*)smem + MISC_OFF) + 8; xcd_barrier(b); } while (0)
    if (PHON(10) && IN(0)) for (int rep_ = 0; rep_ < NREP(10); ++rep_) { if (rep_) { SEAMF(); } { PH_VIEW(); ph_prologue(a, lds, G, bx, tid, wave, lane); } }
    SEAM(0);
    for (int l = 0; l < DEPTH; ++l) {
        const int pb = 1 + 10 * l;
        if (PHON(0) && IN(pb + 0)) { PH_VIEW(); ph_x(a, l, gw, NGW, lane); }
        SEAM(pb + 0);
        if (PHON(1) && IN(pb + 1)) for (int rep_ = 0; rep_ < NREP(1); ++rep_) { if (rep_) { SEAMF(); } { PH_VIEW(); pg8::SchedLin S{G, bx, 96, 33, 1, (const char*)(a.ws + WS_H), (const char*)(a.ws + WS_WI) + (size_t)l * INW * 1024 * 2, 1024, 1024, 0, 0};
            pg8::EpiWin E{(bf16_t*)(a.ws + WS_BIG), a.out, l}; pg8::gemm_phase(lds, 1024, S, E); } }
        SEAM(pb + 1);
        if (PHON(2) && IN(pb + 2)) { PH_VIEW(); ph_thin(a, l, gw, NGW, lane); }
        SEAM(pb + 2);
        if (PHON(3) && IN(pb + 3)) for (int rep_ = 0; rep_ < NREP(3); ++rep_) { if (rep_) { SEAMF(); } { PH_VIEW(); ph_attention<0>(a, l, lds, G, bx); if (ATT_SHADOW) ph_attention<ATT_SHADOW>(a, l, lds, G, bx); } }
        SEAM(pb + 3);
        if (PHON(4) && IN(pb + 4)) for (int rep_ = 0; rep_ < NREP(4); ++rep_) { if (rep_) { SEAMF(); } { PH_VIEW(); pg8::SchedLin S{G, bx, 96, 4, 4, (const char*)(a.ws + WS_BR), (const char*)(a.ws + WS_WBR) + (size_t)l * 4 * 1024 * 512 * 2, BRW, 512, 512 * 2, (size_t)1024 * 512 * 2};
            pg8::EpiBranch E{(const bf16_t*)(a.ws + WS_BIG), (bf16_t*)(a.ws + WS_MRG)}; pg8::gemm_phase(lds, 512, S, E); } }
        SEAM(pb + 4);
        if (PHON(5) && IN(pb + 5)) for (int rep_ = 0; rep_ < NREP(5); ++rep_) { if (rep_) { SEAMF(); } { PH_VIEW(); pg8::SchedLin S{G, bx, 96, 4, 1, (const char*)(a.ws + WS_MRG), (const char*)(a.ws + WS_WO) + (size_t)l * 1024 * 1024 * 2, 1024, 1024, 0, 0};
            pg8::EpiWout E{(const bf16_t*)(a.ws + WS_XB), (const float*)(a.ws + WS_MOD) + (size_t)l * 9 * 6144, (bf16_t*)(a.ws + WS_V)}; pg8::gemm_phase(lds, 1024, S, E); } }
        SEAM(pb + 5);
        if (PHON(6) && IN(pb + 6)) for (int rep_ = 0; rep_ < NREP(6); ++rep_) { if (rep_) { SEAMF(); } { PH_VIEW(); ph_ln1(a, l, lds, tid, gw, NGW, lane); } }
        SEAM(pb + 6);
        if (PHON(7) && IN(pb + 7)) for (int rep_ = 0; rep_ < NREP(7); ++rep_) { if (rep_) { SEAMF(); } { PH_VIEW(); ph_topk(a, lds, G, bx, tid); } }
        SEAM(pb + 7);
        if (PHON(8) && IN(pb + 8)) for (int rep_ = 0; rep_ < NREP(8); ++rep_) { if (rep_) { SEAMF(); } { PH_VIEW(); pg8::SchedGU S{G, bx, (const char*)(a.ws + WS_H), (const char*)(a.ws + WS_WGU) + (size_t)l * 16 * 2048 * 1024 * 2, (const int*)(a.ws + WS_IDX)};
            pg8::EpiGU E{(bf16_t*)(a.ws + WS_HDN)}; pg8::gemm_phase(lds, 1024, S, E); } }
        SEAM(pb + 8);
        if (PHON(9) && IN(pb + 9)) for (int rep_ = 0; rep_ < NREP(9); ++rep_) { if (rep_) { SEAMF(); } { PH_VIEW(); pg8::SchedDown S{G, bx, (const char*)(a.ws + WS_HDN), (const char*)(a.ws + WS_WD) + (size_t)l * 16 * 1024 * 1024 * 2};
            pg8::EpiDown E{(bf16_t*)(a.ws + WS_YE)}; pg8::gemm_phase(lds, 1024, S, E); } }
        SEAM(pb + 9);
    }
    if (PHON(0) && IN(N_PHASES - 1)) { PH_VIEW(); ph_x(a, DEPTH, gw, NGW, lane); }
#undef IN
#undef SEAM
}

extern "C" void kernel_launch(void* const* d_in, const int* in_sizes, int n_in, void* d_out, int out_size, void* d_ws, size_t ws_size, hipStream_t stream) {
    static int grid = 0;
    if (grid == 0) {
        if (n_in != 28 || (size_t)out_size != O_END || ws_size < WS_END) { fprintf(stderr, "kernel_launch: unexpected problem (n_in %d, out %d, ws %zu); nothing launched\n", n_in, out_size, ws_size); grid = -1; return; }
        int dev = 0, cus = 0, per_cu = 0;
        if (hipGetDevice(&dev) != hipSuccess || hipDeviceGetAttribute(&cus, hipDeviceAttributeMultiprocessorCount, dev) != hipSuccess) { grid = -1; return; }
        if (hipFuncSetAttribute((const void*)mk_fwd, hipFuncAttributeMaxDynamicSharedMemorySize, LDS_BYTES) != hipSuccess) { fprintf(stderr, "kernel_launch: hipFuncSetAttribute failed\n"); grid = -1; return; }
        if (hipOccupancyMaxActiveBlocksPerMultiprocessor(&per_cu, (const void*)mk_fwd, 512, LDS_BYTES) != hipSuccess || per_cu < 1) { fprintf(stderr, "kernel_launch: occupancy query reports %d blocks per CU\n", per_cu); }
        (void)hipGetLastError();
        grid = cus;
    }
    if (grid < 0) return;
    (void)hipMemsetAsync((char*)d_ws + WS_CTL, 0, CTL_BYTES, stream);
    Args a{};
    for (int i = 0; i < 28; ++i) a.in[i] = (const float*)d_in[i];
    a.out = (float*)d_out; a.ws = (unsigned char*)d_ws;
#if MK_ONE_LAUNCH
    a.ph_lo = 0; a.ph_hi = N_PHASES;
    hipLaunchKernelGGL(mk_fwd, dim3(grid), dim3(512), LDS_BYTES, stream, a);
#else
    for (int p = 0; p < N_PHASES; ++p) { a.ph_lo = p; a.ph_hi = p + 1; hipLaunchKernelGGL(mk_fwd, dim3(grid), dim3(512), LDS_BYTES, stream, a); }
#endif
}
```

Measured before the change: 6.349 ms.

## Run MoE gate/up and down GEMMs in FP8 with scaled MFMA

Expert weights are quantised to FP8 (scaled by 64) during the transpose prep, the LN1 phase writes the MoE input activations as FP8, and the gate/up epilogue writes the SwiGLU hidden state as FP8. Both expert GEMMs then use the block-scaled 16x16x128 f8f6f4 MFMA with K treated as 512 bf16-equivalents. This halves operand bytes and doubles MFMA throughput for the dominant MoE matmuls. In exchange it adds FP8 quantisation error on activations and weights, and puts s_nop padding before the epilogue.

Result: faster. 5.922 ms (-6.7%).

```diff
diff --git a/kernel.hip b/kernel.hip
--- a/kernel.hip
+++ b/kernel.hip
@@ -26,7 +26,8 @@
 constexpr size_t WS_MOD = 1 * MiB;
 constexpr size_t WS_ROPE = 2 * MiB - 16384;
 constexpr size_t WS_AFF = 2 * MiB, WS_AFFT = WS_AFF + 1572864, WS_SLOT = WS_AFFT + 1572864, WS_IDX = WS_SLOT + 1572864;
-constexpr size_t WS_WI = 8 * MiB, WS_WBR = 74 * MiB, WS_WO = 90 * MiB, WS_WGU = 98 * MiB, WS_WD = 354 * MiB;
+constexpr size_t WS_WI = 8 * MiB, WS_WBR = 74 * MiB, WS_WO = 90 * MiB;
+constexpr size_t WS_WGU8 = 98 * MiB, WS_WD8 = 226 * MiB, WS_WI8 = 290 * MiB, WS_H8 = 306 * MiB;
 constexpr size_t WS_CNAK = 482 * MiB, WS_CNAV = 498 * MiB, WS_CGK = 514 * MiB, WS_CGV = 518 * MiB;
 constexpr size_t WS_H = 522 * MiB, WS_BIG = 570 * MiB, WS_V = WS_BIG, WS_HDN = WS_BIG + 96 * MiB, WS_YE = WS_BIG + 192 * MiB;
 constexpr size_t WS_BR = 966 * MiB, WS_MRG = 1062 * MiB, WS_XB = 1110 * MiB, WS_END = 1158 * MiB;
@@ -43,6 +44,8 @@
 __device__ __forceinline__ unsigned cvt_pk_f16(float lo, float hi) { const h16x2 v = {(_Float16)lo, (_Float16)hi}; return __builtin_bit_cast(unsigned, v); }
 __device__ __forceinline__ float h16lo(unsigned w) { return (float)__builtin_bit_cast(h16x2, w)[0]; }
 __device__ __forceinline__ float h16hi(unsigned w) { return (float)__builtin_bit_cast(h16x2, w)[1]; }
+__device__ __forceinline__ unsigned cvt4_fp8(float a, float b, float c, float d) { int w = 0; w = __builtin_amdgcn_cvt_pk_fp8_f32(a, b, w, false); w = __builtin_amdgcn_cvt_pk_fp8_f32(c, d, w, true); return (unsigned)w; }
+constexpr float W8_SCALE = 64.0f;
 __device__ __forceinline__ float bflo(unsigned w) { return __uint_as_float(w << 16); }
 __device__ __forceinline__ float bfhi(unsigned w) { return __uint_as_float(w & 0xffff0000u); }
 __device__ __forceinline__ int opaque_v(int v) { asm volatile("" : "+v"(v)); return v; }
@@ -145,14 +148,21 @@
 #define PG8_STAGE_B(bufoff, gbase) PG8_STAGE(bufoff, gbase, voffB[0], voffB[1])
 #define PG8_LDA(dst, b, h) do { _Pragma("unroll") for (int m = 0; m < 4; ++m) _Pragma("unroll") for (int k = 0; k < 2; ++k) dst[m][k] = *(const LAS bf16x8*)(lds + PG8_SA(b, h) + aoff + m * 2048 + k * 1024); } while (0)
 #define PG8_LDB(dst, b, h) do { _Pragma("unroll") for (int n = 0; n < 2; ++n) _Pragma("unroll") for (int k = 0; k < 2; ++k) dst[n][k] = *(const LAS bf16x8*)(lds + PG8_SB(b, h) + boff + n * 2048 + k * 1024); } while (0)
-#define PG8_MMA(ai, bj, At, Bt) do { __builtin_amdgcn_s_setprio(1); _Pragma("unroll") for (int m = 0; m < 4; ++m) _Pragma("unroll") for (int n = 0; n < 2; ++n) _Pragma("unroll") for (int k = 0; k < 2; ++k) \
-        acc[ai][bj][m][n] = __builtin_amdgcn_mfma_f32_16x16x32_bf16(Bt[n][k], At[m][k], acc[ai][bj][m][n], 0, 0, 0); __builtin_amdgcn_s_setprio(0); } while (0)
+#define PG8_MMA(ai, bj, At, Bt) do { __builtin_amdgcn_s_setprio(1); _Pragma("unroll") for (int m = 0; m < 4; ++m) _Pragma("unroll") for (int n = 0; n < 2; ++n) { \
+        if constexpr (Epi::FP8) { typedef int v4i_ __attribute__((ext_vector_type(4))); typedef int v8i_ __attribute__((ext_vector_type(8))); \
+            const v8i_ wf = __builtin_shufflevector(__builtin_bit_cast(v4i_, Bt[n][0]), __builtin_bit_cast(v4i_, Bt[n][1]), 0, 1, 2, 3, 4, 5, 6, 7); \
+            const v8i_ af = __builtin_shufflevector(__builtin_bit_cast(v4i_, At[m][0]), __builtin_bit_cast(v4i_, At[m][1]), 0, 1, 2, 3, 4, 5, 6, 7); \
+            asm volatile("v_mfma_scale_f32_16x16x128_f8f6f4 %0, %1, %2, %0, %3, %4 op_sel_hi:[0,0,0]" : "+v"(acc[ai][bj][m][n]) : "v"(wf), "v"(af), "v"(scl_w), "v"(scl_a)); \
+        } else { _Pragma("unroll") for (int k = 0; k < 2; ++k) acc[ai][bj][m][n] = __builtin_amdgcn_mfma_f32_16x16x32_bf16(Bt[n][k], At[m][k], acc[ai][bj][m][n], 0, 0, 0); } } \
+        __builtin_amdgcn_s_setprio(0); } while (0)
 #define PG8_WAIT_V(n) asm volatile("s_waitcnt vmcnt(" #n ")" ::: "memory")
 #define PG8_WAIT_L(n) asm volatile("s_waitcnt lgkmcnt(" #n ")" ::: "memory")
 #define PG8_BAR __builtin_amdgcn_s_barrier()
 #define PG8_SCHED __builtin_amdgcn_sched_barrier(0)
     GUnit cur, nxt; int ui = 0;
     if (!S.next(0, cur)) return;
+    const int scl_w = 0x79797979, scl_a = 0x7f7f7f7f;
+    (void)scl_w; (void)scl_a;
     f32x4 acc[2][2][4][2];
 #pragma unroll
     for (int a = 0; a < 2; ++a)
@@ -194,6 +204,7 @@
             PG8_WAIT_V(8); PG8_WAIT_L(0); PG8_BAR; PG8_MMA(1, 0, At, B0); PG8_MMA(1, 1, At, B1); PG8_BAR; PG8_SCHED;
         }
         if (wr == 0) PG8_BAR;
+        if constexpr (Epi::FP8) asm volatile("s_nop 15\n\ts_nop 15" ::: "memory");
         const bool reset = E(acc, cur, wr, wc, fr, fq);
         if (!has_next) break;
         if (reset) {
@@ -245,24 +256,24 @@
         const int wg = xcd_remap(L, 1536); int e, pm, pn, lb;
         if (wg < 1024) { e = wg >> 6; const int r = wg & 63; pm = r & 7; pn = r >> 3; lb = 16384 + e * 2048; }
         else { const int w2 = wg - 1024; e = w2 >> 5; const int r = w2 & 31; pm = r & 3; pn = r >> 2; lb = e * 1024; }
-        u.pm = pm; u.pn = pn; u.aux = e; u.rowbase = lb + pm * BM; u.A = H; u.B = W + ((size_t)e * 2048 + (size_t)pn * BM) * 1024 * 2; return true;
-    }
-    __device__ __forceinline__ unsigned a_off(const GUnit& u, int row, int col) const { return (unsigned)(idx[u.rowbase + row] * 1024 + col) * 2u; }
+        u.pm = pm; u.pn = pn; u.aux = e; u.rowbase = lb + pm * BM; u.A = H; u.B = W + ((size_t)e * 2048 + (size_t)pn * BM) * 1024; return true;
+    }
+    __device__ __forceinline__ unsigned a_off(const GUnit& u, int row, int col) const { return (unsigned)(idx[u.rowbase + row] * 512 + col) * 2u; }
 };
 struct SchedDown {
     static constexpr bool GATHER = false;
     int G, c; const char* A; const char* W;
-    __device__ __forceinline__ size_t a_hstep() const { return (size_t)HALF * 1024 * 2; }
+    __device__ __forceinline__ size_t a_hstep() const { return (size_t)HALF * 1024; }
     __device__ __forceinline__ bool next(int i, GUnit& u) const {
         const int L = i * G + c; if (L >= 768) return false;
         const int wg = xcd_remap(L, 768); const int pm = wg >> 2, pn = wg & 3; const int e = pm < 64 ? (pm >> 2) : ((pm - 64) >> 3);
-        u.pm = pm; u.pn = pn; u.aux = e; u.rowbase = pm * BM; u.A = A + (size_t)pm * BM * 1024 * 2; u.B = W + ((size_t)e * 1024 + (size_t)pn * BM) * 1024 * 2; return true;
-    }
-    __device__ __forceinline__ unsigned a_off(const GUnit&, int row, int col) const { return (unsigned)(row * 1024 + col) * 2u; }
+        u.pm = pm; u.pn = pn; u.aux = e; u.rowbase = pm * BM; u.A = A + (size_t)pm * BM * 1024; u.B = W + ((size_t)e * 1024 + (size_t)pn * BM) * 1024; return true;
+    }
+    __device__ __forceinline__ unsigned a_off(const GUnit&, int row, int col) const { return (unsigned)(row * 512 + col) * 2u; }
 };
 
 struct EpiWin {
-    static constexpr bool PERM = true; bf16_t* BIG; float* out; int layer;
+    static constexpr bool PERM = true, FP8 = false; bf16_t* BIG; float* out; int layer;
     __device__ __forceinline__ bool operator()(f32x4 (&acc)[2][2][4][2], const GUnit& u, int wr, int wc, int fr, int fq) const {
         const int pm = u.pm, pn = u.pn; const bool gate = pn >= 17;
 #pragma unroll
@@ -293,7 +304,7 @@
     }
 };
 struct EpiBranch {
-    static constexpr bool PERM = true; const bf16_t* BIG; bf16_t* MRG;
+    static constexpr bool PERM = true, FP8 = false; const bf16_t* BIG; bf16_t* MRG;
     __device__ __forceinline__ bool operator()(f32x4 (&acc)[2][2][4][2], const GUnit& u, int wr, int wc, int fr, int fq) const {
         const int nb = u.aux; const bool last = nb == 3; const int dofs = last ? 0 : 1024;
 #pragma unroll
@@ -326,7 +337,7 @@
     }
 };
 struct EpiWout {
-    static constexpr bool PERM = true; const bf16_t* x; const float* mod; bf16_t* V;
+    static constexpr bool PERM = true, FP8 = false; const bf16_t* x; const float* mod; bf16_t* V;
     __device__ __forceinline__ bool operator()(f32x4 (&acc)[2][2][4][2], const GUnit& u, int wr, int wc, int fr, int fq) const {
         const int mr = u.pm < 32 ? 0 : 1 + ((u.pm - 32) >> 3); const float* g1 = mod + mr * 6144 + 2048;
 #pragma unroll
@@ -350,7 +361,7 @@
     }
 };
 struct EpiGU {
-    static constexpr bool PERM = true; bf16_t* HDN;
+    static constexpr bool PERM = true, FP8 = true; unsigned char* HDN8;
     __device__ __forceinline__ bool operator()(f32x4 (&acc)[2][2][4][2], const GUnit& u, int wr, int wc, int fr, int fq) const {
 #pragma unroll
         for (int ai = 0; ai < 2; ++ai)
@@ -360,13 +371,13 @@
                 for (int n = 0; n < 2; ++n)
 #pragma unroll
                     for (int j = 0; j < 4; ++j) { const float g = acc[ai][0][m][n][j], up = acc[ai][1][m][n][j]; h[4 * n + j] = g * sigmoidf_(g) * up; }
-                u32x4 w; w.x = cvt_pk_bf16(h[0], h[1]); w.y = cvt_pk_bf16(h[2], h[3]); w.z = cvt_pk_bf16(h[4], h[5]); w.w = cvt_pk_bf16(h[6], h[7]);
-                *(u32x4*)(HDN + row * 1024 + u.pn * HALF + wc * 32 + 8 * fq) = w; }
+                u32x2 w; w.x = cvt4_fp8(h[0], h[1], h[2], h[3]); w.y = cvt4_fp8(h[4], h[5], h[6], h[7]);
+                *(u32x2*)(HDN8 + row * 1024 + u.pn * HALF + wc * 32 + 8 * fq) = w; }
         return true;
     }
 };
 struct EpiDown {
-    static constexpr bool PERM = true; bf16_t* YE;
+    static constexpr bool PERM = true, FP8 = true; bf16_t* YE;
     __device__ __forceinline__ bool operator()(f32x4 (&acc)[2][2][4][2], const GUnit& u, int wr, int wc, int fr, int fq) const {
 #pragma unroll
         for (int ai = 0; ai < 2; ++ai)
@@ -515,7 +526,7 @@
     }
 }
 
-__device__ __forceinline__ void transpose_item(const float* W, int K, int N, bf16_t* WT, int mode, LAS float* scr, int item, int lane) {
+__device__ __forceinline__ void transpose_item(const float* W, int K, int N, void* WT, int mode, LAS float* scr, int item, int lane, bool fp8 = false) {
     const int nblk = N >> 5, kb = item / nblk, nb = item - kb * nblk, k0 = kb << 6, n0 = nb << 5;
 #pragma unroll 8
     for (int i = 0; i < 32; ++i) { const int kk = 2 * i + (lane >> 5); scr[kk * 33 + (lane & 31)] = W[(size_t)(k0 + kk) * N + n0 + (lane & 31)]; }
@@ -524,8 +535,10 @@
 #pragma unroll
     for (int j = 0; j < 4; ++j) { const int n = (lane >> 3) + 8 * j, nn = n0 + n; const int orow = mode == 0 ? nn : (((nn >> 7) << 8) + (nn & 127) + (mode == 2 ? 128 : 0));
         const LAS float* s = scr + (8 * c) * 33 + n;
-        u32x4 o; o.x = cvt_pk_bf16(s[0 * 33], s[1 * 33]); o.y = cvt_pk_bf16(s[2 * 33], s[3 * 33]); o.z = cvt_pk_bf16(s[4 * 33], s[5 * 33]); o.w = cvt_pk_bf16(s[6 * 33], s[7 * 33]);
-        *(u32x4*)(WT + (size_t)orow * K + k0 + 8 * c) = o; }
+        if (fp8) { u32x2 o; o.x = cvt4_fp8(s[0 * 33] * W8_SCALE, s[1 * 33] * W8_SCALE, s[2 * 33] * W8_SCALE, s[3 * 33] * W8_SCALE); o.y = cvt4_fp8(s[4 * 33] * W8_SCALE, s[5 * 33] * W8_SCALE, s[6 * 33] * W8_SCALE, s[7 * 33] * W8_SCALE);
+            *(u32x2*)((unsigned char*)WT + (size_t)orow * K + k0 + 8 * c) = o; }
+        else { u32x4 o; o.x = cvt_pk_bf16(s[0 * 33], s[1 * 33]); o.y = cvt_pk_bf16(s[2 * 33], s[3 * 33]); o.z = cvt_pk_bf16(s[4 * 33], s[5 * 33]); o.w = cvt_pk_bf16(s[6 * 33], s[7 * 33]);
+            *(u32x4*)((bf16_t*)WT + (size_t)orow * K + k0 + 8 * c) = o; } }
     LDS_WAIT();
 }
 constexpr int NI_WIN = 16 * 264, NI_BR = 3 * 256, NI_WO = 512, NI_E = 16 * 512, LAYER_ITEMS = NI_WIN + NI_BR + NI_WO + 3 * NI_E;
@@ -572,9 +585,9 @@
             if (r < NI_BR) { const int n = r >> 8; transpose_item(a.in[I_WBR] + (size_t)(l * 4 + n) * 512 * 1024, 512, 1024, (bf16_t*)(a.ws + WS_WBR) + (size_t)(l * 4 + n) * 1024 * 512, 0, scr, r & 255, lane); continue; } r -= NI_BR;
             if (r < NI_WO) { transpose_item(a.in[I_WOUT] + (size_t)l * 1024 * 1024, 1024, 1024, (bf16_t*)(a.ws + WS_WO) + (size_t)l * 1024 * 1024, 0, scr, r, lane); continue; } r -= NI_WO;
             const int which = r / NI_E; r -= which * NI_E; const int e = r >> 9; r &= 511; const size_t le = (size_t)(l * 16 + e);
-            if (which == 0) transpose_item(a.in[I_WG] + le * 1048576, 1024, 1024, (bf16_t*)(a.ws + WS_WGU) + le * 2097152, 1, scr, r, lane);
-            else if (which == 1) transpose_item(a.in[I_WU] + le * 1048576, 1024, 1024, (bf16_t*)(a.ws + WS_WGU) + le * 2097152, 2, scr, r, lane);
-            else transpose_item(a.in[I_WDN] + le * 1048576, 1024, 1024, (bf16_t*)(a.ws + WS_WD) + le * 1048576, 0, scr, r, lane);
+            if (which == 0) transpose_item(a.in[I_WG] + le * 1048576, 1024, 1024, a.ws + WS_WGU8 + le * 2097152, 1, scr, r, lane, true);
+            else if (which == 1) transpose_item(a.in[I_WU] + le * 1048576, 1024, 1024, a.ws + WS_WGU8 + le * 2097152, 2, scr, r, lane, true);
+            else transpose_item(a.in[I_WDN] + le * 1048576, 1024, 1024, a.ws + WS_WD8 + le * 1048576, 0, scr, r, lane, true);
         } else if (it < NT_ITEMS + NF_ITEMS) {
             const int r = it - NT_ITEMS, l = r >> 8, g = (r >> 6) & 3, cb = (r >> 4) & 3, db = r & 15, c0 = cb * 32, d0 = db * 64;
             const float* pw = a.in[I_POOLW] + ((size_t)(l * 4 + g) * 128 + c0) * 128;
@@ -740,13 +753,13 @@
     LAS float* wrT = (LAS float*)lds;
     { const float* src = a.in[I_WR] + (size_t)l * 1024 * 16; for (int i = tid; i < 16384; i += 512) wrT[(i & 15) * 1024 + (i >> 4)] = src[i]; }
     __syncthreads();
-    const float* mod = (const float*)(a.ws + WS_MOD); const bf16_t* V = (const bf16_t*)(a.ws + WS_V); bf16_t* H = (bf16_t*)(a.ws + WS_H);
+    const float* mod = (const float*)(a.ws + WS_MOD); const bf16_t* V = (const bf16_t*)(a.ws + WS_V); unsigned char* H8 = a.ws + WS_H8;
     float* aff = (float*)(a.ws + WS_AFF); float* afft = (float*)(a.ws + WS_AFFT);
     const int s = lane & 15, r = lane >> 4;
     const float* gp = a.in[I_LN1G] + l * 1024 + 8 * s; const float* bp = a.in[I_LN1B] + l * 1024 + 8 * s;
     for (int t0 = gw * 4; t0 < NTOK; t0 += NGW * 4) {
         const int tok = t0 + r; const float* mp = mod + (size_t)(l * 9 + modrow_of_tok(tok)) * 6144 + 8 * s; const bf16_t* vr = V + (size_t)tok * D + 8 * s;
-        bf16_t* xo = (bf16_t*)(a.ws + WS_XB) + (size_t)tok * D + 8 * s; bf16_t* ho = H + (size_t)tok * D + 8 * s;
+        bf16_t* xo = (bf16_t*)(a.ws + WS_XB) + (size_t)tok * D + 8 * s; unsigned char* ho = H8 + (size_t)tok * D + 8 * s;
         f32x4 v[16]; float s1 = 0.f;
 #pragma unroll
         for (int c = 0; c < 8; ++c) { const u32x4 w = *(const u32x4*)(vr + 128 * c); v[2 * c] = (f32x4){h16lo(w.x), h16hi(w.x), h16lo(w.y), h16hi(w.y)}; v[2 * c + 1] = (f32x4){h16lo(w.z), h16hi(w.z), h16lo(w.w), h16hi(w.w)}; }
@@ -765,10 +778,11 @@
             for (int h = 0; h < 2; ++h) { const int o = 128 * c + 4 * h; const f32x4 x1 = v[2 * c + h] * rstd * *(const f32x4*)(gp + o) + *(const f32x4*)(bp + o); xx[h] = x1;
                 hh[h] = x1 * (1.0f + *(const f32x4*)(mp + 4 * 1024 + o)) + *(const f32x4*)(mp + 3 * 1024 + o); }
             { u32x4 w; w.x = cvt_pk_f16(xx[0][0], xx[0][1]); w.y = cvt_pk_f16(xx[0][2], xx[0][3]); w.z = cvt_pk_f16(xx[1][0], xx[1][1]); w.w = cvt_pk_f16(xx[1][2], xx[1][3]); *(u32x4*)(xo + 128 * c) = w; }
-            u32x4 w; w.x = cvt_pk_bf16(hh[0][0], hh[0][1]); w.y = cvt_pk_bf16(hh[0][2], hh[0][3]); w.z = cvt_pk_bf16(hh[1][0], hh[1][1]); w.w = cvt_pk_bf16(hh[1][2], hh[1][3]); *(u32x4*)(ho + 128 * c) = w;
+            { u32x2 w; w.x = cvt4_fp8(hh[0][0], hh[0][1], hh[0][2], hh[0][3]); w.y = cvt4_fp8(hh[1][0], hh[1][1], hh[1][2], hh[1][3]); *(u32x2*)(ho + 128 * c) = w; }
 #pragma unroll
             for (int e = 0; e < 16; ++e) { const f32x4 w0 = *(const LAS f32x4*)(wrT + e * 1024 + 128 * c + 8 * s), w1 = *(const LAS f32x4*)(wrT + e * 1024 + 128 * c + 8 * s + 4);
-                p[e] += (hh[0][0] * w0[0] + hh[0][1] * w0[1]) + (hh[0][2] * w0[2] + hh[0][3] * w0[3]) + (hh[1][0] * w1[0] + hh[1][1] * w1[1]) + (hh[1][2] * w1[2] + hh[1][3] * w1[3]); } }
+                p[e] += (hh[0][0] * w0[0] + hh[0][1] * w0[1]) + (hh[0][2] * w0[2] + hh[0][3] * w0[3]) + (hh[1][0] * w1[0] + hh[1][1] * w1[1]) + (hh[1][2] * w1[2] + hh[1][3] * w1[3]); }
+            asm volatile("" ::: "memory"); }
         float mx = -1e30f;
 #pragma unroll
         for (int e = 0; e < 16; ++e) { p[e] = sum16(p[e]); mx = fmaxf(mx, p[e]); }
@@ -886,11 +900,11 @@
         SEAM(pb + 6);
         if (PHON(7) && IN(pb + 7)) for (int rep_ = 0; rep_ < NREP(7); ++rep_) { if (rep_) { SEAMF(); } { PH_VIEW(); ph_topk(a, lds, G, bx, tid); } }
         SEAM(pb + 7);
-        if (PHON(8) && IN(pb + 8)) for (int rep_ = 0; rep_ < NREP(8); ++rep_) { if (rep_) { SEAMF(); } { PH_VIEW(); pg8::SchedGU S{G, bx, (const char*)(a.ws + WS_H), (const char*)(a.ws + WS_WGU) + (size_t)l * 16 * 2048 * 1024 * 2, (const int*)(a.ws + WS_IDX)};
-            pg8::EpiGU E{(bf16_t*)(a.ws + WS_HDN)}; pg8::gemm_phase(lds, 1024, S, E); } }
+        if (PHON(8) && IN(pb + 8)) for (int rep_ = 0; rep_ < NREP(8); ++rep_) { if (rep_) { SEAMF(); } { PH_VIEW(); pg8::SchedGU S{G, bx, (const char*)(a.ws + WS_H8), (const char*)(a.ws + WS_WGU8) + (size_t)l * 16 * 2048 * 1024, (const int*)(a.ws + WS_IDX)};
+            pg8::EpiGU E{a.ws + WS_HDN}; pg8::gemm_phase(lds, 512, S, E); } }
         SEAM(pb + 8);
-        if (PHON(9) && IN(pb + 9)) for (int rep_ = 0; rep_ < NREP(9); ++rep_) { if (rep_) { SEAMF(); } { PH_VIEW(); pg8::SchedDown S{G, bx, (const char*)(a.ws + WS_HDN), (const char*)(a.ws + WS_WD) + (size_t)l * 16 * 1024 * 1024 * 2};
-            pg8::EpiDown E{(bf16_t*)(a.ws + WS_YE)}; pg8::gemm_phase(lds, 1024, S, E); } }
+        if (PHON(9) && IN(pb + 9)) for (int rep_ = 0; rep_ < NREP(9); ++rep_) { if (rep_) { SEAMF(); } { PH_VIEW(); pg8::SchedDown S{G, bx, (const char*)(a.ws + WS_HDN), (const char*)(a.ws + WS_WD8) + (size_t)l * 16 * 1024 * 1024};
+            pg8::EpiDown E{(bf16_t*)(a.ws + WS_YE)}; pg8::gemm_phase(lds, 512, S, E); } }
         SEAM(pb + 9);
     }
     if (PHON(0) && IN(N_PHASES - 1)) { PH_VIEW(); ph_x(a, DEPTH, gw, NGW, lane); }
```
